# Performance work log

Measured on AMD Instinct MI355X. Metric: run time of the kernel, lower is better.

Reference implementation:

```python
"""One inference step (DEPTH layers) of a hybrid decoder: parallel dilated sliding-window attention (ALiBi) and RWKV-7 time mixing on a shared RMS-normalised input, merged by per-channel sigmoid gates, followed by a squared-ReLU MLP and a final RMSNorm.

Inputs:
  x_prompt (BATCH, SEQ, D_MODEL), x_sample (DEC_BATCH, DEC_SEQ, D_MODEL)
  cache_kv_w128  (DEPTH, DEC_BATCH, min(128, PAST_LEN),  2, HG, HEAD_DIM)   last window rows of k/v, group (128,1)
  cache_kv_w512  (DEPTH, DEC_BATCH, min(512, PAST_LEN),  2, HG, HEAD_DIM)   group (512,4)
  cache_kv_w2048 (DEPTH, DEC_BATCH, min(2048, PAST_LEN), 2, HG, HEAD_DIM)   group (2048,16)
  state_wkv   (DEPTH, DEC_BATCH, RWKV_HEADS, RWKV_N, RWKV_N)  RWKV-7 matrix state S[v, k]
  state_shift (DEPTH, DEC_BATCH, SHIFT_WIDTH)  previous token's projected RWKV columns (token shift)
  then the weights.
Returns the tuple
  (y_prompt (BATCH,SEQ,D), y_sample (DEC_BATCH,DEC_SEQ,D),
   kv128_p (DEPTH,BATCH,min(128,SEQ),2,HG,HEAD_DIM), kv512_p (..min(512,SEQ)..), kv2048_p (..min(2048,SEQ)..),
   wkv_p (DEPTH,BATCH,RWKV_HEADS,RWKV_N,RWKV_N), shift_p (DEPTH,BATCH,SHIFT_WIDTH),
   kv128_s (DEPTH,DEC_BATCH,DEC_SEQ,2,HG,HEAD_DIM), kv512_s, kv2048_s (same shape),
   wkv_s (DEPTH,DEC_BATCH,RWKV_HEADS,RWKV_N,RWKV_N), shift_s (DEPTH,DEC_BATCH,SHIFT_WIDTH)).
kv*_p are the last window rows the prompt leaves behind; kv*_s are the DEC_SEQ new rows to append to each window buffer.
"""
import jax, jax.numpy as jnp
from jax import lax

D_MODEL = 1024
BATCH = 8
SEQ = 2048
DEPTH = 1
DEC_BATCH = 32
DEC_SEQ = 1
PAST_LEN = 16384

HEAD_DIM = 64
ATTN_GROUPS = ((128, 1), (512, 4), (2048, 16))
N_GROUPS = 3
HG = 4
N_ATTN_HEADS = N_GROUPS * HG
ATTN_WIDTH = N_ATTN_HEADS * HEAD_DIM
ATTN_OUT_WIDTH = HG * HEAD_DIM
BAND = 128
RWKV_N = 64
RWKV_WIDTH = D_MODEL // 2
RWKV_HEADS = RWKV_WIDTH // RWKV_N
DECAY_LORA = 64
AAA_LORA = 64
GATE_LORA = 128
SHIFT_WIDTH = 3 * RWKV_WIDTH + DECAY_LORA + AAA_LORA + GATE_LORA
D_FF = 4 * D_MODEL
IN_WIDTH = 3 * ATTN_WIDTH + SHIFT_WIDTH + 2 * D_MODEL
NORM_EPS = 1e-6
GN_EPS = 64e-5
NEG_INF = -1e30


def rms_norm(x, g):
    xf = x.astype(jnp.float32)
    y = xf * lax.rsqrt(jnp.mean(xf * xf, axis=-1, keepdims=True) + NORM_EPS)
    return (y * g.astype(jnp.float32)).astype(x.dtype)


def alibi_slopes():
    h = jnp.arange(1, N_ATTN_HEADS + 1, dtype=jnp.float32)
    return jnp.exp2(-8.0 * h / N_ATTN_HEADS)


def dilated_attn_prompt(q, k, v, dil, slopes):
    """q,k,v (B,S,H,Dh). Query t reads t, t-dil, ..., t-BAND*dil (>=0). Residue classes mod dil
    are gathered by stride, then a banded block pattern (current + previous 128-block) is used.
    Returns out (B,S,H,Dh) f32 and log-sum-exp (B,S,H) f32."""
    B, S, H, Dh = q.shape
    f32 = jnp.float32
    span = dil * BAND
    Sp = -(-S // span) * span
    L = Sp // dil
    nb = L // BAND

    def to_blocks(t):
        t = jnp.pad(t.astype(f32), ((0, 0), (0, Sp - S), (0, 0), (0, 0)))
        t = t.reshape(B, L, dil, H, Dh).transpose(0, 2, 1, 3, 4)
        return t.reshape(B, dil, nb, BAND, H, Dh)

    def with_prev(t):
        prev = jnp.concatenate([jnp.zeros_like(t[:, :, :1]), t[:, :, :-1]], axis=2)
        return jnp.concatenate([prev, t], axis=3)

    qb, kb, vb = to_blocks(q), to_blocks(k), to_blocks(v)
    k2, v2 = with_prev(kb), with_prev(vb)
    s = jnp.einsum('brnqhd,brnkhd->brnhqk', qb, k2) * (HEAD_DIM ** -0.5)
    qi = jnp.arange(BAND)[:, None]
    kj = jnp.arange(2 * BAND)[None, :]
    delta = BAND + qi - kj
    band = (delta >= 0) & (delta <= BAND)
    valid = band[None] & ((jnp.arange(nb)[:, None, None] > 0) | (kj[None] >= BAND))
    bias = -slopes[:, None, None] * (delta * dil).astype(f32)[None]
    s = jnp.where(valid[None, None, :, None], s + bias, NEG_INF)
    lse = jax.nn.logsumexp(s, axis=-1)
    p = jnp.exp(s - lse[..., None])
    o = jnp.einsum('brnhqk,brnkhd->brnqhd', p, v2)
    o = o.reshape(B, dil, L, H, Dh).transpose(0, 2, 1, 3, 4).reshape(B, Sp, H, Dh)[:, :S]
    lse = lse.transpose(0, 1, 2, 4, 3).reshape(B, dil, L, H).transpose(0, 2, 1, 3).reshape(B, Sp, H)[:, :S]
    return o, lse


def dilated_attn_sample(q, k_new, v_new, kv_buf, dil, slopes):
    """q,k_new,v_new (B,T,H,Dh); kv_buf (B,Lb,2,H,Dh) holds positions PAST_LEN-Lb..PAST_LEN-1.
    Keys at strides of dil gathered from [buffer ; new rows]."""
    B, T, H, Dh = q.shape
    f32 = jnp.float32
    Lb = kv_buf.shape[1]
    k_all = jnp.concatenate([kv_buf[:, :, 0].astype(f32), k_new.astype(f32)], axis=1)
    v_all = jnp.concatenate([kv_buf[:, :, 1].astype(f32), v_new.astype(f32)], axis=1)
    m = jnp.arange(BAND + 1)
    idx = Lb + jnp.arange(T)[:, None] - dil * m[None, :]
    valid = idx >= 0
    idx = jnp.maximum(idx, 0)
    kg = k_all[:, idx]
    vg = v_all[:, idx]
    s = jnp.einsum('bthd,btmhd->bthm', q.astype(f32), kg) * (HEAD_DIM ** -0.5)
    s = s - slopes[None, None, :, None] * (m * dil).astype(f32)[None, None, None, :]
    s = jnp.where(valid[None, :, None, :], s, NEG_INF)
    lse = jax.nn.logsumexp(s, axis=-1)
    p = jnp.exp(s - lse[..., None])
    o = jnp.einsum('bthm,btmhd->bthd', p, vg)
    return o, lse


def wkv_scan(r, decay, k, v, a_vec, b_vec, S0):
    """Per-token RWKV-7 recurrence. Inputs (B,T,H,N) f32, S0 (B,H,N,N) indexed [v, k].
    S_t = S_{t-1} diag(w_t) + (S_{t-1} a_t) b_t^T + v_t k_t^T ;  y_t = S_t r_t."""
    def step(S, inp):
        r_t, w_t, k_t, v_t, a_t, b_t = inp
        sa = jnp.einsum('bhvk,bhk->bhv', S, a_t)
        S = S * w_t[:, :, None, :] + sa[..., None] * b_t[:, :, None, :] + v_t[..., None] * k_t[:, :, None, :]
        y = jnp.einsum('bhvk,bhk->bhv', S, r_t)
        return S, y
    xs = tuple(t.transpose(1, 0, 2, 3) for t in (r, decay, k, v, a_vec, b_vec))
    S, ys = lax.scan(step, S0.astype(jnp.float32), xs)
    return ys.transpose(1, 0, 2, 3), S


def rwkv_mix(zb, S0, w):
    """zb (B,T,SHIFT_WIDTH): token-shifted RWKV columns of the combined projection."""
    B, T, _ = zb.shape
    H, N, R = RWKV_HEADS, RWKV_N, RWKV_WIDTH
    zf = zb.astype(jnp.float32)
    r, k, v, zw, za, zg = jnp.split(zf, [R, 2 * R, 3 * R, 3 * R + DECAY_LORA, 3 * R + DECAY_LORA + AAA_LORA], axis=-1)
    w_log = -jax.nn.softplus(-(w['w0'] + jnp.tanh(zw) @ w['w_lora_up'])) - 0.5
    decay = jnp.exp(-jnp.exp(w_log))
    a = jax.nn.sigmoid(w['a0'] + za @ w['a_lora_up'])
    g = jax.nn.sigmoid(zg) @ w['g_lora_up']
    kk = (k * w['k_k']).reshape(B, T, H, N)
    kk = kk / jnp.maximum(jnp.sqrt(jnp.sum(kk * kk, axis=-1, keepdims=True)), 1e-12)
    k = k * (1.0 + (a - 1.0) * w['k_a'])
    hd = lambda t: t.reshape(B, T, H, N)
    r_h, k_h, v_h, a_h, d_h = hd(r), hd(k), hd(v), hd(a), hd(decay)
    y, S = wkv_scan(r_h, d_h, k_h, v_h, -kk, kk * a_h, S0)
    mu = jnp.mean(y, axis=-1, keepdims=True)
    var = jnp.mean(jnp.square(y - mu), axis=-1, keepdims=True)
    yn = ((y - mu) * lax.rsqrt(var + GN_EPS)).reshape(B, T, R) * w['gn_g'] + w['gn_b']
    bonus = (jnp.sum(r_h * k_h * w['r_k'], axis=-1, keepdims=True) * v_h).reshape(B, T, R)
    return ((yn + bonus) * g).astype(zb.dtype), S


def block(x, kv_bufs, S0, shift_prev, w):
    """One trunk layer. kv_bufs None -> prompt (fresh sequences); else tuple of window buffers."""
    B, T, _ = x.shape
    h = rms_norm(x, w['norm1_g'])
    z = h @ w['w_in']
    za, zb, zg = jnp.split(z, [3 * ATTN_WIDTH, 3 * ATTN_WIDTH + SHIFT_WIDTH], axis=-1)
    q, k, v = [t.reshape(B, T, N_ATTN_HEADS, HEAD_DIM) for t in jnp.split(za, 3, axis=-1)]
    slopes = alibi_slopes()
    outs, lses, kv_new = [], [], []
    for gi, (win, dil) in enumerate(ATTN_GROUPS):
        sl = slice(gi * HG, (gi + 1) * HG)
        qg, kg, vg = q[:, :, sl], k[:, :, sl], v[:, :, sl]
        if kv_bufs is None:
            o, l = dilated_attn_prompt(qg, kg, vg, dil, slopes[sl])
            rows = min(win, T)
            kv_new.append(jnp.stack([kg[:, T - rows:], vg[:, T - rows:]], axis=2))
        else:
            o, l = dilated_attn_sample(qg, kg, vg, kv_bufs[gi], dil, slopes[sl])
            kv_new.append(jnp.stack([kg, vg], axis=2))
        outs.append(o)
        lses.append(l)
    wts = jax.nn.softmax(jnp.stack(lses), axis=0)
    attn = jnp.sum(wts[..., None] * jnp.stack(outs), axis=0).reshape(B, T, ATTN_OUT_WIDTH).astype(x.dtype)
    z_prev = jnp.concatenate([shift_prev[:, None].astype(zb.dtype), zb[:, :-1]], axis=1)
    zb_mix = zb + (z_prev - zb) * w['mu_shift']
    rwkv, S = rwkv_mix(zb_mix, S0, w)
    gate = jax.nn.sigmoid((zg + w['b_gate']).astype(jnp.float32))
    gate_a, gate_b = gate[..., :D_MODEL], gate[..., D_MODEL:]
    merged = gate_a * (attn @ w['w_proj_a']) + gate_b * (rwkv @ w['w_proj_b'])
    x = x + merged.astype(x.dtype) @ w['w_out']
    hm = rms_norm(x, w['norm2_g'])
    x = x + jnp.square(jax.nn.relu(hm @ w['w_up'])) @ w['w_down']
    return x, kv_new[0], kv_new[1], kv_new[2], S, zb[:, -1]


def setup_inputs(seed: int = 0) -> dict:
    key = jax.random.key(seed)
    ks = list(jax.random.split(key, 40))
    f32 = jnp.float32

    def nrm(i, shape, scale):
        return scale * jax.random.normal(ks[i], shape, f32)

    def unif(i, shape, lo, hi):
        return jax.random.uniform(ks[i], shape, f32, lo, hi)

    Dd = DEPTH
    buf = lambda win: min(win, PAST_LEN)
    return {
        "x_prompt": nrm(0, (BATCH, SEQ, D_MODEL), 1.0),
        "x_sample": nrm(1, (DEC_BATCH, DEC_SEQ, D_MODEL), 1.0),
        "cache_kv_w128": nrm(2, (Dd, DEC_BATCH, buf(128), 2, HG, HEAD_DIM), 1.0),
        "cache_kv_w512": nrm(3, (Dd, DEC_BATCH, buf(512), 2, HG, HEAD_DIM), 1.0),
        "cache_kv_w2048": nrm(4, (Dd, DEC_BATCH, buf(2048), 2, HG, HEAD_DIM), 1.0),
        "state_wkv": nrm(5, (Dd, DEC_BATCH, RWKV_HEADS, RWKV_N, RWKV_N), 0.3),
        "state_shift": nrm(6, (Dd, DEC_BATCH, SHIFT_WIDTH), 1.0),
        "norm1_g": 1.0 + nrm(7, (Dd, D_MODEL), 0.05),
        "w_in": nrm(8, (Dd, D_MODEL, IN_WIDTH), D_MODEL ** -0.5),
        "b_gate": nrm(9, (Dd, 2 * D_MODEL), 0.1),
        "mu_shift": unif(10, (Dd, SHIFT_WIDTH), 0.0, 1.0),
        "w0": unif(11, (Dd, RWKV_WIDTH), -6.0, -0.5),
        "w_lora_up": nrm(12, (Dd, DECAY_LORA, RWKV_WIDTH), DECAY_LORA ** -0.5),
        "a0": nrm(13, (Dd, RWKV_WIDTH), 0.5),
        "a_lora_up": nrm(14, (Dd, AAA_LORA, RWKV_WIDTH), AAA_LORA ** -0.5),
        "g_lora_up": nrm(15, (Dd, GATE_LORA, RWKV_WIDTH), GATE_LORA ** -0.5),
        "k_k": 0.85 + nrm(16, (Dd, RWKV_WIDTH), 0.05),
        "k_a": 1.0 + nrm(17, (Dd, RWKV_WIDTH), 0.05),
        "r_k": nrm(18, (Dd, RWKV_HEADS, RWKV_N), 0.3),
        "gn_g": 1.0 + nrm(19, (Dd, RWKV_WIDTH), 0.05),
        "gn_b": nrm(20, (Dd, RWKV_WIDTH), 0.02),
        "w_proj_a": nrm(21, (Dd, ATTN_OUT_WIDTH, D_MODEL), ATTN_OUT_WIDTH ** -0.5),
        "w_proj_b": nrm(22, (Dd, RWKV_WIDTH, D_MODEL), RWKV_WIDTH ** -0.5),
        "w_out": nrm(23, (Dd, D_MODEL, D_MODEL), D_MODEL ** -0.5),
        "norm2_g": 1.0 + nrm(24, (Dd, D_MODEL), 0.05),
        "w_up": nrm(25, (Dd, D_MODEL, D_FF), D_MODEL ** -0.5),
        "w_down": nrm(26, (Dd, D_FF, D_MODEL), D_FF ** -0.5),
        "normf_g": 1.0 + nrm(27, (D_MODEL,), 0.05),
    }


def reference(x_prompt, x_sample, cache_kv_w128, cache_kv_w512, cache_kv_w2048, state_wkv, state_shift,
              norm1_g, w_in, b_gate, mu_shift, w0, w_lora_up, a0, a_lora_up, g_lora_up, k_k, k_a, r_k,
              gn_g, gn_b, w_proj_a, w_proj_b, w_out, norm2_g, w_up, w_down, normf_g):
    B = x_prompt.shape[0]
    xp, xs = x_prompt, x_sample
    per_p, per_s = [], []
    for l in range(DEPTH):
        w = dict(norm1_g=norm1_g[l], w_in=w_in[l], b_gate=b_gate[l], mu_shift=mu_shift[l], w0=w0[l],
                 w_lora_up=w_lora_up[l], a0=a0[l], a_lora_up=a_lora_up[l], g_lora_up=g_lora_up[l],
                 k_k=k_k[l], k_a=k_a[l], r_k=r_k[l], gn_g=gn_g[l], gn_b=gn_b[l], w_proj_a=w_proj_a[l],
                 w_proj_b=w_proj_b[l], w_out=w_out[l], norm2_g=norm2_g[l], w_up=w_up[l], w_down=w_down[l])
        S0p = jnp.zeros((B, RWKV_HEADS, RWKV_N, RWKV_N), jnp.float32)
        sh0p = jnp.zeros((B, SHIFT_WIDTH), xp.dtype)
        out_p = block(xp, None, S0p, sh0p, w)
        xp = out_p[0]
        per_p.append(out_p[1:])
        out_s = block(xs, (cache_kv_w128[l], cache_kv_w512[l], cache_kv_w2048[l]), state_wkv[l], state_shift[l], w)
        xs = out_s[0]
        per_s.append(out_s[1:])
    y_prompt = rms_norm(xp, normf_g)
    y_sample = rms_norm(xs, normf_g)
    kv128_p = jnp.stack([e[0] for e in per_p])
    kv512_p = jnp.stack([e[1] for e in per_p])
    kv2048_p = jnp.stack([e[2] for e in per_p])
    wkv_p = jnp.stack([e[3] for e in per_p])
    shift_p = jnp.stack([e[4] for e in per_p])
    kv128_s = jnp.stack([e[0] for e in per_s])
    kv512_s = jnp.stack([e[1] for e in per_s])
    kv2048_s = jnp.stack([e[2] for e in per_s])
    wkv_s = jnp.stack([e[3] for e in per_s])
    shift_s = jnp.stack([e[4] for e in per_s])
    return (y_prompt, y_sample, kv128_p, kv512_p, kv2048_p, wkv_p, shift_p, kv128_s, kv512_s, kv2048_s, wkv_s, shift_s)
```

## Files before the change

### kernel.hip

```cpp
#include <hip/hip_runtime.h>
#include <hip/hip_cooperative_groups.h>
#include <cstdio>
#include <cstdint>
namespace cg = cooperative_groups;
namespace pg8 {
#define PG8_LAS __attribute__((address_space(3)))
typedef unsigned short bf16_t;
typedef short bf16x8 __attribute__((ext_vector_type(8)));
typedef float f32x4 __attribute__((ext_vector_type(4)));
typedef unsigned u32x4 __attribute__((ext_vector_type(4)));
constexpr int BM = 256, BK = 64, HALF = 128, HTB = HALF * BK * 2  , STAGE_BYTES = 8 * HTB, NXCD = 8, WGM = 8;

__host__ __device__ __forceinline__ int lds_byte(int r, int c) { const int st = (r >> 4) * 2 + (c >> 5), rr = r & 15, cc = c & 31, ob = rr * 64 + cc * 2; return st * 1024 + (ob ^ (((ob >> 9) & 1) << 5)); }
__host__ __device__ __forceinline__ void stage_rc(int b, int& R, int& C) { const int st = b / 1024, sb = b % 1024, swz = sb ^ (((sb >> 9) & 1) << 5); R = (st >> 1) * 16 + swz / 64; C = (st & 1) * 32 + (swz % 64) / 2; }
__host__ __device__ __forceinline__ int perm32(int rho) { const int n = rho >> 4, i = rho & 15; return 8 * (i >> 2) + 4 * n + (i & 3); }

struct Unit { int pm, pn; };
struct Gemm { const bf16_t* A; const bf16_t* Bt; int M, N, K; };

struct StaticOrder {
    int nM, nN, nwg, G, c;
    __host__ __device__ void init(int M, int N, int G_, int c_) { nM = M / BM; nN = N / BM; nwg = nM * nN; G = G_; c = c_; }
    __host__ __device__ bool next(int i, Unit& u) const {
        const long L = (long)i * G + c; if (L >= nwg) return false;
        int wgid = (int)L; { const int q = nwg / NXCD, r = nwg % NXCD, xcd = wgid % NXCD, off = wgid / NXCD; wgid = (xcd < r ? xcd * (q + 1) : r * (q + 1) + (xcd - r) * q) + off; }
        const int nig = WGM * nN, gid = wgid / nig, fm = gid * WGM, gsz = (nM - fm) < WGM ? (nM - fm) : WGM;
        u.pm = fm + ((wgid % nig) % gsz); u.pn = (wgid % nig) / gsz; return true;
    }
    __device__ __forceinline__ void a_ready(const Unit&) const {}
    __device__ __forceinline__ void done(const Unit&) const {}
};

__device__ __forceinline__ unsigned cvt_pk_bf16(float lo, float hi) { unsigned r; asm volatile("v_cvt_pk_bf16_f32 %0, %1, %2" : "=v"(r) : "v"(lo), "v"(hi)); return r; }
template <class Epi, class Sched, bool ALIGN_EPI = false, bool SP2 = false>
__device__ __forceinline__ void gemm_phase(PG8_LAS unsigned char* lds, const Gemm g, const Sched& S, const Epi& E) {
    const int tid = threadIdx.x, wid = __builtin_amdgcn_readfirstlane(tid >> 6), lane = tid & 63, wr = wid >> 2, wc = wid & 3, fr = lane & 15, fq = lane >> 4;
    const int K = g.K, nt = K / BK;
    unsigned voffA[2], voffB[2];
#pragma unroll
    for (int i = 0; i < 2; ++i) { int R, C; stage_rc(tid * 16 + i * 8192, R, C); const int Rb = Epi::PERM ? ((R & ~31) + perm32(R & 31)) : R;
        voffA[i] = (unsigned)(R * K + C) * 2u; voffB[i] = (unsigned)(Rb * K + C) * 2u; }
    const size_t kstep = (size_t)(BK * 2);
    const size_t hstep = (size_t)HALF * K * 2;
    const size_t tstep = 2 * hstep;
    const unsigned ldsw = (unsigned)wid * 1024u;
    const int aoff = lds_byte(wr * 64 + fr, fq * 8), boff = lds_byte(wc * 32 + fr, fq * 8);
#define PG8_SA(b, h) (((b) * 2 + (h)) * HTB)
#define PG8_SB(b, h) ((4 + (b) * 2 + (h)) * HTB)
#define PG8_STAGE(bufoff, gbase, voff) do { _Pragma("unroll") for (int _i = 0; _i < 2; ++_i) \
        __builtin_amdgcn_global_load_lds((const unsigned*)((const char*)(gbase) + (voff)[_i]), (PG8_LAS unsigned*)(lds + (bufoff) + ldsw + _i * 8192), 16, 0, 0); } while (0)
#define PG8_LDA(dst, b, h) do { _Pragma("unroll") for (int m = 0; m < 4; ++m) _Pragma("unroll") for (int k = 0; k < 2; ++k) dst[m][k] = *(const PG8_LAS bf16x8*)(lds + PG8_SA(b, h) + aoff + m * 2048 + k * 1024); } while (0)
#define PG8_LDB(dst, b, h) do { _Pragma("unroll") for (int n = 0; n < 2; ++n) _Pragma("unroll") for (int k = 0; k < 2; ++k) dst[n][k] = *(const PG8_LAS bf16x8*)(lds + PG8_SB(b, h) + boff + n * 2048 + k * 1024); } while (0)
#define PG8_MMA(ai, bj, At, Bt) do { __builtin_amdgcn_s_setprio(1); _Pragma("unroll") for (int m = 0; m < 4; ++m) _Pragma("unroll") for (int n = 0; n < 2; ++n) _Pragma("unroll") for (int k = 0; k < 2; ++k) \
        acc[ai][bj][m][n] = __builtin_amdgcn_mfma_f32_16x16x32_bf16(Bt[n][k], At[m][k], acc[ai][bj][m][n], 0, 0, 0); __builtin_amdgcn_s_setprio(0); } while (0)
#define PG8_WAIT_V(n) asm volatile("s_waitcnt vmcnt(" #n ")" ::: "memory")
#define PG8_WAIT_L(n) asm volatile("s_waitcnt lgkmcnt(" #n ")" ::: "memory")
#define PG8_BAR __builtin_amdgcn_s_barrier()
#define PG8_SCHED __builtin_amdgcn_sched_barrier(0)
    Unit cur, nxt; int ui = 0;
    if (!S.next(0, cur)) return;
    f32x4 acc[2][2][4][2];
#pragma unroll
    for (int a = 0; a < 2; ++a)
#pragma unroll
        for (int b = 0; b < 2; ++b)
#pragma unroll
            for (int m = 0; m < 4; ++m)
#pragma unroll
                for (int n = 0; n < 2; ++n) acc[a][b][m][n] = (f32x4){0.f, 0.f, 0.f, 0.f};
    bf16x8 At[4][2], B0[2][2], B1[2][2];
    const char* cA = (const char*)g.A + (size_t)cur.pm * tstep; const char* cB = (const char*)g.Bt + (size_t)cur.pn * tstep;
    S.a_ready(cur);
    if constexpr (SP2) {
        PG8_STAGE(PG8_SB(0, 0), cB, voffB); PG8_STAGE(PG8_SB(0, 1), cB + hstep, voffB); PG8_STAGE(PG8_SA(0, 0), cA, voffA); PG8_STAGE(PG8_SA(0, 1), cA + hstep, voffA);
        if (wr == 1) PG8_BAR;
        PG8_WAIT_V(2); PG8_BAR;
        PG8_STAGE(PG8_SB(1, 0), cB + kstep, voffB); PG8_STAGE(PG8_SA(1, 0), cA + kstep, voffA); PG8_STAGE(PG8_SB(1, 1), cB + hstep + kstep, voffB);
        PG8_WAIT_V(6); PG8_BAR;
    } else {
        PG8_STAGE(PG8_SB(0, 0), cB, voffB); PG8_STAGE(PG8_SA(0, 0), cA, voffA); PG8_STAGE(PG8_SB(0, 1), cB + hstep, voffB); PG8_STAGE(PG8_SA(0, 1), cA + hstep, voffA);
        if (wr == 1) PG8_BAR;
        PG8_WAIT_V(4); PG8_BAR;
        PG8_STAGE(PG8_SB(1, 0), cB + kstep, voffB); PG8_STAGE(PG8_SA(1, 0), cA + kstep, voffA); PG8_STAGE(PG8_SB(1, 1), cB + hstep + kstep, voffB);
        PG8_WAIT_V(6); PG8_BAR;
    }
    for (;;) {
        const bool has_next = S.next(ui + 1, nxt);
        const char* nA = has_next ? (const char*)g.A + (size_t)nxt.pm * tstep : cA; const char* nB = has_next ? (const char*)g.Bt + (size_t)nxt.pn * tstep : cB;
        for (int t = 0; t < nt; t += 2) {
            const bool last = (t == nt - 2);
            const char* a1 = cA + (size_t)(t + 1) * kstep;
            const char* a2 = last ? nA : cA + (size_t)(t + 2) * kstep; const char* b2 = last ? nB : cB + (size_t)(t + 2) * kstep;
            const char* a3 = a2 + kstep; const char* b3 = b2 + kstep;
            if (last && has_next) S.a_ready(nxt);
            if constexpr (SP2) {
            PG8_LDB(B0, 0, 0); PG8_LDB(B1, 0, 1); PG8_SCHED; PG8_LDA(At, 0, 0); PG8_STAGE(PG8_SA(1, 1), a1 + hstep, voffA);
            PG8_WAIT_V(8); PG8_WAIT_L(0); PG8_BAR; PG8_MMA(0, 0, At, B0); PG8_MMA(0, 1, At, B1); PG8_BAR; PG8_SCHED;
            PG8_LDA(At, 0, 1); PG8_STAGE(PG8_SB(0, 0), b2, voffB); PG8_STAGE(PG8_SB(0, 1), b2 + hstep, voffB); PG8_STAGE(PG8_SA(0, 0), a2, voffA);
            PG8_WAIT_V(8); PG8_WAIT_L(0); PG8_BAR; PG8_MMA(1, 0, At, B0); PG8_MMA(1, 1, At, B1); PG8_BAR; PG8_SCHED;
            PG8_LDB(B0, 1, 0); PG8_LDB(B1, 1, 1); PG8_SCHED; PG8_LDA(At, 1, 0); PG8_STAGE(PG8_SA(0, 1), a2 + hstep, voffA);
            PG8_WAIT_V(8); PG8_WAIT_L(0); PG8_BAR; PG8_MMA(0, 0, At, B0); PG8_MMA(0, 1, At, B1); PG8_BAR; PG8_SCHED;
            PG8_LDA(At, 1, 1); PG8_STAGE(PG8_SB(1, 0), b3, voffB); PG8_STAGE(PG8_SB(1, 1), b3 + hstep, voffB); PG8_STAGE(PG8_SA(1, 0), a3, voffA);
            PG8_WAIT_V(8); PG8_WAIT_L(0); PG8_BAR; PG8_MMA(1, 0, At, B0); PG8_MMA(1, 1, At, B1); PG8_BAR; PG8_SCHED;
            } else {
            PG8_LDB(B0, 0, 0); PG8_SCHED; PG8_LDA(At, 0, 0); PG8_STAGE(PG8_SA(1, 1), a1 + hstep, voffA);
            PG8_WAIT_L(8); PG8_BAR; PG8_WAIT_L(0); PG8_MMA(0, 0, At, B0); PG8_BAR; PG8_SCHED;
            PG8_LDB(B1, 0, 1); PG8_STAGE(PG8_SB(0, 0), b2, voffB);
            PG8_BAR; PG8_WAIT_L(0); PG8_MMA(0, 1, At, B1); PG8_BAR;
            PG8_LDA(At, 0, 1); PG8_STAGE(PG8_SA(0, 0), a2, voffA);
            PG8_BAR; PG8_WAIT_L(0); PG8_MMA(1, 0, At, B0); PG8_BAR; PG8_SCHED;
            PG8_STAGE(PG8_SB(0, 1), b2 + hstep, voffB);
            PG8_WAIT_V(6); PG8_BAR; PG8_MMA(1, 1, At, B1); PG8_BAR;
            PG8_LDB(B0, 1, 0); PG8_SCHED; PG8_LDA(At, 1, 0); PG8_STAGE(PG8_SA(0, 1), a2 + hstep, voffA);
            PG8_WAIT_L(8); PG8_BAR; PG8_WAIT_L(0); PG8_MMA(0, 0, At, B0); PG8_BAR; PG8_SCHED;
            PG8_LDB(B1, 1, 1); PG8_STAGE(PG8_SB(1, 0), b3, voffB);
            PG8_BAR; PG8_WAIT_L(0); PG8_MMA(0, 1, At, B1); PG8_BAR;
            PG8_LDA(At, 1, 1); PG8_STAGE(PG8_SA(1, 0), a3, voffA);
            PG8_BAR; PG8_WAIT_L(0); PG8_MMA(1, 0, At, B0); PG8_BAR; PG8_SCHED;
            PG8_STAGE(PG8_SB(1, 1), b3 + hstep, voffB);
            PG8_WAIT_V(6); PG8_BAR; PG8_MMA(1, 1, At, B1); PG8_BAR;
            }
        }
        if constexpr (ALIGN_EPI) { if (wr == 0) PG8_BAR; }
        if constexpr (!Epi::AFTER_DRAIN) { E(acc, cur, wr, wc, fr, fq); S.done(cur); }
        if (!has_next) break;
#pragma unroll
        for (int a = 0; a < 2; ++a)
#pragma unroll
            for (int b = 0; b < 2; ++b)
#pragma unroll
                for (int m = 0; m < 4; ++m)
#pragma unroll
                    for (int n = 0; n < 2; ++n) acc[a][b][m][n] = (f32x4){0.f, 0.f, 0.f, 0.f};
        cur = nxt; cA = nA; cB = nB; ++ui;
        if constexpr (ALIGN_EPI) { if (wr == 1) PG8_BAR; }
    }
    PG8_WAIT_V(0);
    if constexpr (!ALIGN_EPI) { if (wr == 0) PG8_BAR; }
    PG8_BAR;
    if constexpr (Epi::AFTER_DRAIN) { E.fused(acc, cur, wr, wc, fr, fq, lds, wid, lane); S.done(cur); }
#undef PG8_SA
#undef PG8_SB
#undef PG8_STAGE
#undef PG8_LDA
#undef PG8_LDB
#undef PG8_MMA
#undef PG8_WAIT_V
#undef PG8_WAIT_L
#undef PG8_BAR
#undef PG8_SCHED
}
}

#ifndef PROBE_PREP
#define PROBE_PREP 1
#endif
#ifndef PROBE_SEQ
#define PROBE_SEQ 1
#endif
#ifndef PROBE_ATTN
#define PROBE_ATTN 1
#endif
#ifndef MK_USE_CG
#define MK_USE_CG 1
#endif
namespace mk {
using pg8::bf16_t; using pg8::bf16x8; using pg8::f32x4; using pg8::u32x4; using pg8::Unit; using pg8::cvt_pk_bf16;
typedef unsigned u32x2 __attribute__((ext_vector_type(2)));
typedef float f32x16 __attribute__((ext_vector_type(16)));
#define LAS __attribute__((address_space(3)))

constexpr int T_ = 2048, NB_ = 8, M_ = NB_ * T_, MS_ = 32, D_ = 1024, NIN_ = 6144, FF_ = 4096;
constexpr int QKVW = 2304, ZBW = 1792, GTW = 2048;
constexpr float NORM_EPS = 1e-6f, GN_EPS = 64e-5f;
constexpr size_t O_Y = 0, O_YS = O_Y + (size_t)M_ * D_, O_KV128P = O_YS + (size_t)MS_ * D_, O_KV512P = O_KV128P + (size_t)NB_ * 128 * 512,
                 O_KV2048P = O_KV512P + (size_t)NB_ * 512 * 512, O_WKVP = O_KV2048P + (size_t)NB_ * 2048 * 512, O_SHIFTP = O_WKVP + (size_t)NB_ * 8 * 4096,
                 O_KV128S = O_SHIFTP + (size_t)NB_ * ZBW, O_KV512S = O_KV128S + (size_t)MS_ * 512, O_KV2048S = O_KV512S + (size_t)MS_ * 512,
                 O_WKVS = O_KV2048S + (size_t)MS_ * 512, O_SHIFTS = O_WKVS + (size_t)MS_ * 8 * 4096, O_END = O_SHIFTS + (size_t)MS_ * ZBW;
constexpr size_t MiB = 1u << 20, KiB = 1u << 10;
constexpr size_t WS_CTL = 0, CTL_ZERO_BYTES = 1 * MiB;
constexpr size_t CTL_SS1 = 64 * KiB, CTL_SS1S = 128 * KiB, CTL_SS2 = 192 * KiB, CTL_SS2S = 256 * KiB, CTL_BAR = 512 * KiB;
constexpr size_t WS_WIN = 2 * MiB, WS_WA = 14 * MiB, WS_WB = 14 * MiB + 512 * KiB, WS_WO = 16 * MiB, WS_WUP = 18 * MiB, WS_WDN = 26 * MiB;
constexpr size_t WS_WL = 34 * MiB, WS_AL = WS_WL + 64 * KiB, WS_GL = WS_WL + 128 * KiB;
constexpr size_t WS_SMALL = 35 * MiB;
constexpr size_t SM_H1S = 0, SM_ZS = 64 * KiB, SM_ATTS = 832 * KiB, SM_RWS = 848 * KiB, SM_MGS = 880 * KiB, SM_X1GS = 944 * KiB, SM_US = 1024 * KiB;
constexpr size_t WS_H1 = 38 * MiB, WS_QKV = 70 * MiB, WS_ZB = 142 * MiB, WS_U = 70 * MiB, WS_GATE = 198 * MiB, WS_OG = 262 * MiB, WS_LSE = 286 * MiB,
                 WS_Y = 287 * MiB, WS_G = 319 * MiB, WS_BON = 351 * MiB, WS_TMP = 287 * MiB, WS_REC = 383 * MiB, WS_ATT = 383 * MiB, WS_RW = 391 * MiB, WS_MG = 407 * MiB, WS_END = 481 * MiB;
constexpr int RING_BYTES = 131072, MISC_OFF = RING_BYTES + 320, LDS_BYTES = 147456;

__device__ __forceinline__ float bf2f(unsigned short h) { return __builtin_bit_cast(float, (unsigned)h << 16); }
__device__ __forceinline__ unsigned f2bf(float f) { unsigned u = __builtin_bit_cast(unsigned, f); return (u + 0x7fffu + ((u >> 16) & 1u)) >> 16; }
__device__ __forceinline__ unsigned pk2(float lo, float hi) { return f2bf(lo) | (f2bf(hi) << 16); }
__device__ __forceinline__ float sigm(float x) { return __builtin_amdgcn_rcpf(1.f + __expf(-x)); }
__device__ __forceinline__ float tanh_fast(float x) { return 1.f - 2.f * __builtin_amdgcn_rcpf(1.f + __expf(2.f * x)); }
__device__ __forceinline__ void store8bf(bf16_t* p, f32x4 v0, f32x4 v1) { u32x4 w; w.x = cvt_pk_bf16(v0[0], v0[1]); w.y = cvt_pk_bf16(v0[2], v0[3]); w.z = cvt_pk_bf16(v1[0], v1[1]); w.w = cvt_pk_bf16(v1[2], v1[3]); *(u32x4*)p = w; }
__device__ __forceinline__ void store4bf(bf16_t* p, f32x4 v) { u32x2 w; w.x = cvt_pk_bf16(v[0], v[1]); w.y = cvt_pk_bf16(v[2], v[3]); *(u32x2*)p = w; }
__device__ __forceinline__ f32x4 load4bf(const bf16_t* p) { const u32x2 w = *(const u32x2*)p; f32x4 r; r[0] = __builtin_bit_cast(float, w.x << 16); r[1] = __builtin_bit_cast(float, w.x & 0xffff0000u); r[2] = __builtin_bit_cast(float, w.y << 16); r[3] = __builtin_bit_cast(float, w.y & 0xffff0000u); return r; }
template <int CTRL> __device__ __forceinline__ float dppf(float v) { return __builtin_bit_cast(float, __builtin_amdgcn_update_dpp(0, __builtin_bit_cast(int, v), CTRL, 0xF, 0xF, true)); }
__device__ __forceinline__ float red16(float v) { v += dppf<0xB1>(v); v += dppf<0x4E>(v); v += dppf<0x141>(v); v += dppf<0x140>(v); return v; }
__device__ __forceinline__ float red8(float v) { v += dppf<0xB1>(v); v += dppf<0x4E>(v); v += dppf<0x141>(v); return v; }
__device__ __forceinline__ float wave_sum(float v) {
#pragma unroll
    for (int o = 1; o < 64; o <<= 1) v += __shfl_xor(v, o);
    return v;
}
__device__ __forceinline__ float wave_max(float v) {
#pragma unroll
    for (int o = 1; o < 64; o <<= 1) v = fmaxf(v, __shfl_xor(v, o));
    return v;
}

#define XB_TMO      128
#define XB_XCNT(j)  (256  + 64 * (j))
#define XB_XSUB(j)  (1280 + 64 * (j))
#define XB_XGEN(j)  (2304 + 64 * (j))
#define XB_TOP      3328
#define XB_TOPGEN   3392
#define XCD_BAR_WORDS 3456
#define XB_SPIN_CAP (1u << 18)

__device__ __forceinline__ unsigned xb_ld(unsigned* p)              { return __hip_atomic_load(p, __ATOMIC_RELAXED, __HIP_MEMORY_SCOPE_AGENT); }
__device__ __forceinline__ unsigned xb_add(unsigned* p, unsigned v) { return __hip_atomic_fetch_add(p, v, __ATOMIC_RELAXED, __HIP_MEMORY_SCOPE_AGENT); }
__device__ __forceinline__ unsigned xb_xcc_id() { return (unsigned)__builtin_amdgcn_s_getreg((3 << 11) | 20) & 0xFu; }
#define XB_SPIN(cond, bar) do { unsigned _sp = 0; while (cond) { __builtin_amdgcn_s_sleep(1); \
    if ((++_sp & 255u) == 0u) { if (xb_ld(&(bar)[XB_TMO])) break; if (_sp > XB_SPIN_CAP) { atomicAdd(&(bar)[XB_TMO], 1u); break; } } } } while (0)

struct XcdBarrier {
    unsigned* bar; unsigned x;
    volatile LAS unsigned* st;
};

__device__ __forceinline__ XcdBarrier xcd_barrier_post(unsigned* bar, volatile LAS unsigned* st) {
    XcdBarrier b; b.bar = bar; b.x = xb_xcc_id(); b.st = st;
    if (threadIdx.x == 0) (void)xb_add(&bar[XB_XCNT(b.x)], 1u);
    return b;
}
__device__ __forceinline__ void xcd_barrier_complete(unsigned* bar, unsigned x, unsigned& nloc, unsigned& nx) {
    const unsigned G = gridDim.x * gridDim.y * gridDim.z;
    unsigned sum, cnt, mine, sp = 0u;
    for (;;) {
        sum = 0u; cnt = 0u; mine = 0u;
#pragma unroll
        for (unsigned j = 0; j < 16; ++j) { const unsigned c = xb_ld(&bar[XB_XCNT(j)]); sum += c; cnt += (c > 0u) ? 1u : 0u; mine = (j == x) ? c : mine; }
        if (sum == G) break;
        __builtin_amdgcn_s_sleep(1);
        if ((++sp & 255u) == 0u) { if (xb_ld(&bar[XB_TMO])) break; if (sp > XB_SPIN_CAP) { atomicAdd(&bar[XB_TMO], 1u); break; } }
    }
    nloc = mine > 0u ? mine : 1u; nx = cnt > 0u ? cnt : 1u;
}

__device__ __forceinline__ void xcd_barrier(const XcdBarrier& b) {
    asm volatile("s_waitcnt vmcnt(0)" ::: "memory");
    __syncthreads();
    if (threadIdx.x == 0) {
        unsigned* bar = b.bar;
        __builtin_amdgcn_s_waitcnt(0);
        unsigned nloc = b.st[0], nx = b.st[1];
        if (nloc == 0u) { xcd_barrier_complete(bar, b.x, nloc, nx); b.st[0] = nloc; b.st[1] = nx; }
        const unsigned old = xb_add(&bar[XB_XSUB(b.x)], 1u);
        const unsigned gen = old / nloc;
        if (old + 1u == (gen + 1u) * nloc) {
            __builtin_amdgcn_fence(__ATOMIC_RELEASE, "agent");
            asm volatile("s_waitcnt vmcnt(0)" ::: "memory");
            const unsigned og = xb_add(&bar[XB_TOP], 1u);
            const unsigned tg = og / nx;
            if (og + 1u == (tg + 1u) * nx) xb_add(&bar[XB_TOPGEN], 1u);
            else XB_SPIN(xb_ld(&bar[XB_TOPGEN]) == tg, bar);
            __builtin_amdgcn_fence(__ATOMIC_ACQUIRE, "agent");
            xb_add(&bar[XB_XGEN(b.x)], 1u);
            asm volatile("s_waitcnt vmcnt(0)" ::: "memory");
        } else {
            XB_SPIN(xb_ld(&bar[XB_XGEN(b.x)]) == gen, bar);
            __builtin_amdgcn_fence(__ATOMIC_ACQUIRE, "agent");
            asm volatile("s_waitcnt vmcnt(0)" ::: "memory");
        }
    }
    __syncthreads();
}

struct EpiZ {
    static constexpr bool PERM = true, AFTER_DRAIN = false;
    bf16_t* QKV; bf16_t* ZB; bf16_t* GATE; const float* b_gate; float* out;
    __device__ __forceinline__ void operator()(const f32x4 (&acc)[2][2][4][2], const Unit& u, int wr, int wc, int fr, int fq) const {
        const int pn = u.pn;
#pragma unroll
        for (int ai = 0; ai < 2; ++ai)
#pragma unroll
            for (int m = 0; m < 4; ++m) {
                const int row = u.pm * 256 + ai * 128 + wr * 64 + m * 16 + fr; const int b = row >> 11, t = row & 2047;
#pragma unroll
                for (int bj = 0; bj < 2; ++bj) {
                    const int col = pn * 256 + bj * 128 + wc * 32 + 8 * fq;
                    const f32x4 v0 = acc[ai][bj][m][0], v1 = acc[ai][bj][m][1];
                    if (pn < 9) {
                        store8bf(QKV + (size_t)row * QKVW + col, v0, v1);
                        if (col >= 768) {
                            const int kvsel = col >= 1536 ? 1 : 0; const int cc = col - 768 - kvsel * 768; const int head = cc >> 6, g = head >> 2, hs = head & 3, d = cc & 63;
                            const int rows_g = 128 << (2 * g); const int j = t - (T_ - rows_g);
                            if (j >= 0) { float* dst = out + (g == 0 ? O_KV128P : (g == 1 ? O_KV512P : O_KV2048P)) + ((size_t)(b * rows_g + j) * 2 + kvsel) * 256 + hs * 64 + d; *(f32x4*)dst = v0; *(f32x4*)(dst + 4) = v1; }
                        }
                    } else if (pn < 16) {
                        const int c = col - QKVW; store8bf(ZB + (size_t)row * ZBW + c, v0, v1);
                        if (t == T_ - 1) { float* dst = out + O_SHIFTP + (size_t)b * ZBW + c; *(f32x4*)dst = v0; *(f32x4*)(dst + 4) = v1; }
                    } else {
                        const int c = col - 4096; const f32x4 b0 = *(const f32x4*)(b_gate + c), b1 = *(const f32x4*)(b_gate + c + 4); f32x4 g0, g1;
#pragma unroll
                        for (int e = 0; e < 4; ++e) { g0[e] = sigm(v0[e] + b0[e]); g1[e] = sigm(v1[e] + b1[e]); }
                        store8bf(GATE + (size_t)row * GTW + c, g0, g1);
                    }
                }
            }
    }
};
struct EpiPA {
    static constexpr bool PERM = false, AFTER_DRAIN = false;
    const bf16_t* GATE; float* TMP;
    __device__ __forceinline__ void operator()(const f32x4 (&acc)[2][2][4][2], const Unit& u, int wr, int wc, int fr, int fq) const {
#pragma unroll
        for (int ai = 0; ai < 2; ++ai)
#pragma unroll
            for (int m = 0; m < 4; ++m) { const int row = u.pm * 256 + ai * 128 + wr * 64 + m * 16 + fr;
#pragma unroll
                for (int bj = 0; bj < 2; ++bj)
#pragma unroll
                    for (int n = 0; n < 2; ++n) { const int col = u.pn * 256 + bj * 128 + wc * 32 + 16 * n + 4 * fq;
                        const f32x4 ga = load4bf(GATE + (size_t)row * GTW + col); *(f32x4*)(TMP + (size_t)row * D_ + col) = ga * acc[ai][bj][m][n]; }
                asm volatile("" ::: "memory"); }
    }
};
struct EpiPB {
    static constexpr bool PERM = false, AFTER_DRAIN = false;
    const bf16_t* GATE; const float* TMP; bf16_t* MG;
    __device__ __forceinline__ void operator()(const f32x4 (&acc)[2][2][4][2], const Unit& u, int wr, int wc, int fr, int fq) const {
#pragma unroll
        for (int ai = 0; ai < 2; ++ai)
#pragma unroll
            for (int m = 0; m < 4; ++m) { const int row = u.pm * 256 + ai * 128 + wr * 64 + m * 16 + fr;
#pragma unroll
                for (int bj = 0; bj < 2; ++bj)
#pragma unroll
                    for (int n = 0; n < 2; ++n) { const int col = u.pn * 256 + bj * 128 + wc * 32 + 16 * n + 4 * fq;
                        const f32x4 gb = load4bf(GATE + (size_t)row * GTW + D_ + col); const f32x4 t = *(const f32x4*)(TMP + (size_t)row * D_ + col);
                        store4bf(MG + (size_t)row * D_ + col, t + gb * acc[ai][bj][m][n]); }
                asm volatile("" ::: "memory"); }
    }
};
template <bool WRITE_XG> struct EpiRes {
    static constexpr bool PERM = false, AFTER_DRAIN = false;
    const float* xin; float* xo; bf16_t* XG; const float* g; float* SS;
    __device__ __forceinline__ void operator()(const f32x4 (&acc)[2][2][4][2], const Unit& u, int wr, int wc, int fr, int fq) const {
#pragma unroll
        for (int ai = 0; ai < 2; ++ai)
#pragma unroll
            for (int m = 0; m < 4; ++m) { const int row = u.pm * 256 + ai * 128 + wr * 64 + m * 16 + fr; float ss = 0.f;
#pragma unroll
                for (int bj = 0; bj < 2; ++bj)
#pragma unroll
                    for (int n = 0; n < 2; ++n) { const int col = u.pn * 256 + bj * 128 + wc * 32 + 16 * n + 4 * fq;
                        const f32x4 x1 = *(const f32x4*)(xin + (size_t)row * D_ + col) + acc[ai][bj][m][n];
                        *(f32x4*)(xo + (size_t)row * D_ + col) = x1; ss += (x1[0] * x1[0] + x1[1] * x1[1]) + (x1[2] * x1[2] + x1[3] * x1[3]);
                        if (WRITE_XG) { const f32x4 gg = *(const f32x4*)(g + col); store4bf(XG + (size_t)row * D_ + col, x1 * gg); } }
                ss += __shfl_xor(ss, 16); ss += __shfl_xor(ss, 32);
                if (fq == 0) atomicAdd(SS + row, ss);
                asm volatile("" ::: "memory"); }
    }
};
struct EpiUp {
    static constexpr bool PERM = true, AFTER_DRAIN = false;
    const float* SS; bf16_t* U;
    __device__ __forceinline__ void operator()(const f32x4 (&acc)[2][2][4][2], const Unit& u, int wr, int wc, int fr, int fq) const {
#pragma unroll
        for (int ai = 0; ai < 2; ++ai)
#pragma unroll
            for (int m = 0; m < 4; ++m) { const int row = u.pm * 256 + ai * 128 + wr * 64 + m * 16 + fr; const float rs = rsqrtf(SS[row] * (1.f / D_) + NORM_EPS);
#pragma unroll
                for (int bj = 0; bj < 2; ++bj) { const int col = u.pn * 256 + bj * 128 + wc * 32 + 8 * fq; f32x4 v0 = acc[ai][bj][m][0] * rs, v1 = acc[ai][bj][m][1] * rs;
#pragma unroll
                    for (int e = 0; e < 4; ++e) { const float a = fmaxf(v0[e], 0.f), b = fmaxf(v1[e], 0.f); v0[e] = a * a; v1[e] = b * b; }
                    store8bf(U + (size_t)row * FF_ + col, v0, v1); } }
    }
};

struct SP { float* ZS; const float* b_gate; float* out; const float* xs; const float* g2; bf16_t* MGS; bf16_t* X1GS; bf16_t* US; float* SS1S; float* SS2S; };
template <int MODE> __device__ __forceinline__ void sample_gemm(LAS unsigned char* lds, const bf16_t* A1, int K1, const bf16_t* B1, const bf16_t* A2, int K2, const bf16_t* B2, int N, const SP p) {
    const int tid = threadIdx.x, wid = tid >> 6, lane = tid & 63, r = lane & 31, hh = lane >> 5;
    LAS float* P = (LAS float*)lds;
    for (int tile = blockIdx.x; tile < N / 32; tile += gridDim.x) {
        const int n0 = tile * 32;
        f32x16 acc1, acc2;
#pragma unroll
        for (int i = 0; i < 16; ++i) { acc1[i] = 0.f; acc2[i] = 0.f; }
        { const int kw = K1 / 8; const bf16_t* ap = A1 + (size_t)r * K1 + wid * kw + 8 * hh; const bf16_t* bp = B1 + (size_t)(n0 + r) * K1 + wid * kw + 8 * hh;
#pragma unroll 4
          for (int k = 0; k < kw; k += 16) { const bf16x8 a = *(const bf16x8*)(ap + k), b = *(const bf16x8*)(bp + k); acc1 = __builtin_amdgcn_mfma_f32_32x32x16_bf16(a, b, acc1, 0, 0, 0); } }
        if (K2 > 0) { const int kw = K2 / 8; const bf16_t* ap = A2 + (size_t)r * K2 + wid * kw + 8 * hh; const bf16_t* bp = B2 + (size_t)(n0 + r) * K2 + wid * kw + 8 * hh;
#pragma unroll 4
          for (int k = 0; k < kw; k += 16) { const bf16x8 a = *(const bf16x8*)(ap + k), b = *(const bf16x8*)(bp + k); acc2 = __builtin_amdgcn_mfma_f32_32x32x16_bf16(a, b, acc2, 0, 0, 0); } }
#pragma unroll
        for (int reg = 0; reg < 16; ++reg) { const int row = (reg & 3) + 8 * (reg >> 2) + 4 * hh; P[wid * 1024 + row * 32 + r] = acc1[reg]; if (K2 > 0) P[8192 + wid * 1024 + row * 32 + r] = acc2[reg]; }
        __syncthreads();
        const int row = tid >> 4, c2 = (tid & 15) * 2, col = n0 + c2;
        float s1a = 0.f, s1b = 0.f, s2a = 0.f, s2b = 0.f;
#pragma unroll
        for (int w = 0; w < 8; ++w) { s1a += P[w * 1024 + row * 32 + c2]; s1b += P[w * 1024 + row * 32 + c2 + 1]; if (K2 > 0) { s2a += P[8192 + w * 1024 + row * 32 + c2]; s2b += P[8192 + w * 1024 + row * 32 + c2 + 1]; } }
        if (MODE == 0) {
            p.ZS[(size_t)row * NIN_ + col] = s1a; p.ZS[(size_t)row * NIN_ + col + 1] = s1b;
            if (col >= 768 && col < QKVW) { const int kvsel = col >= 1536 ? 1 : 0; const int cc = col - 768 - kvsel * 768; const int head = cc >> 6, g = head >> 2, hs = head & 3, d = cc & 63;
                float* dst = p.out + (g == 0 ? O_KV128S : (g == 1 ? O_KV512S : O_KV2048S)) + ((size_t)row * 2 + kvsel) * 256 + hs * 64 + d; dst[0] = s1a; dst[1] = s1b; }
            else if (col >= QKVW && col < 4096) { float* dst = p.out + O_SHIFTS + (size_t)row * ZBW + (col - QKVW); dst[0] = s1a; dst[1] = s1b; }
        } else if (MODE == 1) {
            const float* zg = p.ZS + (size_t)row * NIN_ + 4096;
            const float ga0 = sigm(zg[col] + p.b_gate[col]), ga1 = sigm(zg[col + 1] + p.b_gate[col + 1]), gb0 = sigm(zg[D_ + col] + p.b_gate[D_ + col]), gb1 = sigm(zg[D_ + col + 1] + p.b_gate[D_ + col + 1]);
            *(unsigned*)(p.MGS + (size_t)row * D_ + col) = pk2(ga0 * s1a + gb0 * s2a, ga1 * s1b + gb1 * s2b);
        } else if (MODE == 2 || MODE == 4) {
            const float* xin = (MODE == 2) ? p.xs : (p.out + O_YS); float* xo = p.out + O_YS;
            const float x0 = xin[(size_t)row * D_ + col] + s1a, x1 = xin[(size_t)row * D_ + col + 1] + s1b;
            xo[(size_t)row * D_ + col] = x0; xo[(size_t)row * D_ + col + 1] = x1;
            if (MODE == 2) *(unsigned*)(p.X1GS + (size_t)row * D_ + col) = pk2(x0 * p.g2[col], x1 * p.g2[col + 1]);
            float ss = x0 * x0 + x1 * x1; ss = red16(ss);
            if ((tid & 15) == 0) atomicAdd((MODE == 2 ? p.SS1S : p.SS2S) + row, ss);
        } else if (MODE == 3) {
            const float rs = rsqrtf(p.SS1S[row] * (1.f / D_) + NORM_EPS); const float a = fmaxf(rs * s1a, 0.f), b = fmaxf(rs * s1b, 0.f);
            *(unsigned*)(p.US + (size_t)row * FF_ + col) = pk2(a * a, b * b);
        }
        __syncthreads();
    }
}

__device__ __forceinline__ void p0_transpose_item(const float* W, int K, int N, bf16_t* WT, LAS float* scr, int item, int lane) {
    const int nblk = N / 32, kb = item / nblk, nb = item % nblk, k0 = 64 * kb, n0 = 32 * nb;
#pragma unroll 8
    for (int i = 0; i < 32; ++i) { const int kk = 2 * i + (lane >> 5); scr[kk * 33 + (lane & 31)] = W[(size_t)(k0 + kk) * N + n0 + (lane & 31)]; }
    asm volatile("s_waitcnt lgkmcnt(0)" ::: "memory");
    const int c = lane & 7;
#pragma unroll
    for (int j = 0; j < 4; ++j) { const int n = (lane >> 3) + 8 * j; const LAS float* s = scr + (8 * c) * 33 + n;
        u32x4 o; o.x = pk2(s[0 * 33], s[1 * 33]); o.y = pk2(s[2 * 33], s[3 * 33]); o.z = pk2(s[4 * 33], s[5 * 33]); o.w = pk2(s[6 * 33], s[7 * 33]);
        *(u32x4*)(WT + (size_t)(n0 + n) * K + k0 + 8 * c) = o; }
    asm volatile("s_waitcnt lgkmcnt(0)" ::: "memory");
}
__device__ __forceinline__ void rms_row_to_bf16(const float* xrow, const float* g, bf16_t* orow, int lane) {
    f32x4 v[4]; float s = 0.f;
#pragma unroll
    for (int j = 0; j < 4; ++j) { v[j] = *((const f32x4*)xrow + lane + 64 * j); s += (v[j][0] * v[j][0] + v[j][1] * v[j][1]) + (v[j][2] * v[j][2] + v[j][3] * v[j][3]); }
    const float rs = rsqrtf(wave_sum(s) * (1.f / D_) + NORM_EPS);
#pragma unroll
    for (int j = 0; j < 4; ++j) { const f32x4 gg = *((const f32x4*)g + lane + 64 * j); store4bf(orow + 4 * (lane + 64 * j), v[j] * rs * gg); }
}

constexpr int AT_KS = 0, AT_VT = 36864, AT_PS = 72704;
__device__ __forceinline__ void attn_unit(LAS unsigned char* lds, int item, const bf16_t* QKV, bf16_t* OG, float* LSE) {
    int tid_ = threadIdx.x; asm volatile("" : "+v"(tid_));
    const int tid = tid_, wid = __builtin_amdgcn_readfirstlane(tid >> 6), lane = tid & 63, fr = lane & 15, fq = lane >> 4;
    const int blk = item & 15, hs = (item >> 4) & 3, g = (item >> 6) % 3, b = item / 192;
    const int dsh = 2 * g, dil = 1 << dsh, nbk = 16 >> dsh, r = blk / nbk, n = blk % nbk, h = g * 4 + hs;
    const float slope = exp2f(-8.0f * (float)(h + 1) / 12.0f);
    const bf16_t* base = QKV + (size_t)b * T_ * QKVW;
    LAS unsigned char* Ks = lds + AT_KS; LAS unsigned char* Vt = lds + AT_VT; LAS unsigned char* Ps = lds + AT_PS + wid * (16 * 336);
#pragma unroll
    for (int i = 0; i < 4; ++i) { const int c = tid + 512 * i, row = c >> 3, part = c & 7; const int e = (n - 1) * 128 + row;
        u32x4 v = (u32x4){0u, 0u, 0u, 0u}; if (e >= 0) v = *(const u32x4*)(base + (size_t)((e << dsh) + r) * QKVW + 768 + h * 64 + part * 8);
        *(LAS u32x4*)(Ks + row * 144 + part * 16) = v; }
#pragma unroll
    for (int i = 0; i < 4; ++i) { const int key = tid & 255, part = (tid >> 8) + 2 * i; const int e = (n - 1) * 128 + key;
        u32x4 v = (u32x4){0u, 0u, 0u, 0u}; if (e >= 0) v = *(const u32x4*)(base + (size_t)((e << dsh) + r) * QKVW + 1536 + h * 64 + part * 8);
        LAS unsigned short* dst = (LAS unsigned short*)(Vt + (part * 8) * 560 + key * 2);
        dst[0 * 280] = (unsigned short)(v.x & 0xffff); dst[1 * 280] = (unsigned short)(v.x >> 16); dst[2 * 280] = (unsigned short)(v.y & 0xffff); dst[3 * 280] = (unsigned short)(v.y >> 16);
        dst[4 * 280] = (unsigned short)(v.z & 0xffff); dst[5 * 280] = (unsigned short)(v.z >> 16); dst[6 * 280] = (unsigned short)(v.w & 0xffff); dst[7 * 280] = (unsigned short)(v.w >> 16); }
    for (int idx = tid; idx < 64 * 12; idx += 512) { const int d = idx / 12, k2 = idx % 12; *(LAS unsigned*)(Vt + d * 560 + (256 + 2 * k2) * 2) = 0u; }
    const int qi = 16 * wid + fr; const int tq = ((n * 128 + qi) << dsh) + r;
    const bf16x8 qa0 = *(const bf16x8*)(base + (size_t)tq * QKVW + h * 64 + 8 * fq), qa1 = *(const bf16x8*)(base + (size_t)tq * QKVW + h * 64 + 32 + 8 * fq);
    __syncthreads();
    f32x4 s[10];
    float mx[4] = {-3.0e38f, -3.0e38f, -3.0e38f, -3.0e38f};
#pragma unroll
    for (int jt = 0; jt < 10; ++jt) {
        const int jtile = wid + jt; f32x4 a = (f32x4){0.f, 0.f, 0.f, 0.f};
        if (jtile < 16) {
            const bf16x8 k0 = *(const LAS bf16x8*)(Ks + (jtile * 16 + fr) * 144 + fq * 16), k1 = *(const LAS bf16x8*)(Ks + (jtile * 16 + fr) * 144 + 64 + fq * 16);
            a = __builtin_amdgcn_mfma_f32_16x16x32_bf16(qa0, k0, a, 0, 0, 0); a = __builtin_amdgcn_mfma_f32_16x16x32_bf16(qa1, k1, a, 0, 0, 0);
        }
        const int j = jtile * 16 + fr;
#pragma unroll
        for (int e = 0; e < 4; ++e) { const int i = 16 * wid + 4 * fq + e; const int delta = 128 + i - j;
            const bool valid = (jtile < 16) && (delta >= 0) && (delta <= 128) && (n > 0 || j >= 128);
            const float sc = valid ? (a[e] * 0.125f - slope * (float)(delta << dsh)) : -1.0e30f; a[e] = sc; mx[e] = fmaxf(mx[e], sc); }
        s[jt] = a;
    }
    float lsum[4];
#pragma unroll
    for (int e = 0; e < 4; ++e) { float m = mx[e]; m = fmaxf(m, __shfl_xor(m, 1)); m = fmaxf(m, __shfl_xor(m, 2)); m = fmaxf(m, __shfl_xor(m, 4)); m = fmaxf(m, __shfl_xor(m, 8)); mx[e] = m; lsum[e] = 0.f; }
#pragma unroll
    for (int jt = 0; jt < 10; ++jt)
#pragma unroll
        for (int e = 0; e < 4; ++e) { const float p = __expf(s[jt][e] - mx[e]); lsum[e] += p; *(LAS unsigned short*)(Ps + (4 * fq + e) * 336 + (jt * 16 + fr) * 2) = (unsigned short)f2bf(p); }
#pragma unroll
    for (int e = 0; e < 4; ++e) { float l = lsum[e]; l += __shfl_xor(l, 1); l += __shfl_xor(l, 2); l += __shfl_xor(l, 4); l += __shfl_xor(l, 8); lsum[e] = l; }
    asm volatile("s_waitcnt lgkmcnt(0)" ::: "memory");
    f32x4 o[4];
#pragma unroll
    for (int nt = 0; nt < 4; ++nt) o[nt] = (f32x4){0.f, 0.f, 0.f, 0.f};
#pragma unroll
    for (int ks = 0; ks < 5; ++ks) {
        const bf16x8 pa = *(const LAS bf16x8*)(Ps + fr * 336 + (32 * ks + 8 * fq) * 2);
#pragma unroll
        for (int nt = 0; nt < 4; ++nt) { const bf16x8 vb = *(const LAS bf16x8*)(Vt + (nt * 16 + fr) * 560 + (16 * wid + 32 * ks + 8 * fq) * 2); o[nt] = __builtin_amdgcn_mfma_f32_16x16x32_bf16(pa, vb, o[nt], 0, 0, 0); }
    }
#pragma unroll
    for (int e = 0; e < 4; ++e) { const int i = 16 * wid + 4 * fq + e; const int t = ((n * 128 + i) << dsh) + r; const size_t row = (size_t)b * T_ + t; const float inv = 1.f / lsum[e];
#pragma unroll
        for (int nt = 0; nt < 4; ++nt) OG[row * 768 + h * 64 + nt * 16 + fr] = (bf16_t)f2bf(o[nt][e] * inv);
        if (fr == 0) LSE[row * 12 + h] = mx[e] + __logf(lsum[e]); }
    __syncthreads();
}

__device__ __forceinline__ void sample_attn(LAS unsigned char* lds, int b, const float* ZS, const float* c128, const float* c512, const float* c2048, bf16_t* ATTS) {
    const int tid = threadIdx.x, wid = tid >> 6, lane = tid & 63;
    LAS float* qs = (LAS float*)lds;
    LAS float* sc = qs + 256;
    LAS float* og = sc + 4 * 132;
    LAS float* ls = og + 768;
    LAS float* lsm = ls + 12;
    const float* z = ZS + (size_t)b * NIN_;
    for (int g = 0; g < 3; ++g) {
        const int dsh = 2 * g, Lb = 128 << dsh; const float* cache = g == 0 ? c128 : (g == 1 ? c512 : c2048);
        const float* cb = cache + (size_t)b * Lb * 512;
        if (tid < 256) qs[tid] = z[g * 256 + tid];
        __syncthreads();
        { const int hs = tid >> 7, mi = tid & 127, m = mi + 1; const float slope = exp2f(-8.0f * (float)(g * 4 + hs + 1) / 12.0f);
          const float* kr = cb + (size_t)(Lb - (m << dsh)) * 512 + hs * 64; float d = 0.f;
#pragma unroll
          for (int i = 0; i < 16; ++i) { const f32x4 kv = *(const f32x4*)(kr + 4 * i); const f32x4 qv = *(const LAS f32x4*)(qs + hs * 64 + 4 * i); d += (kv[0] * qv[0] + kv[1] * qv[1]) + (kv[2] * qv[2] + kv[3] * qv[3]); }
          sc[hs * 132 + m] = d * 0.125f - slope * (float)(m << dsh);
          if (mi == 0) { const float* kn = z + 768 + (g * 4 + hs) * 64; float d0 = 0.f; for (int i = 0; i < 64; ++i) d0 += kn[i] * qs[hs * 64 + i]; sc[hs * 132] = d0 * 0.125f; } }
        __syncthreads();
        if (wid < 4) { const int hs = wid; float v0 = sc[hs * 132 + lane], v1 = sc[hs * 132 + 64 + lane], v2 = lane == 0 ? sc[hs * 132 + 128] : -3.0e38f;
            const float mxx = wave_max(fmaxf(fmaxf(v0, v1), v2)); const float p0 = __expf(v0 - mxx), p1 = __expf(v1 - mxx), p2 = lane == 0 ? __expf(v2 - mxx) : 0.f;
            const float l = wave_sum(p0 + p1 + p2); sc[hs * 132 + lane] = p0; sc[hs * 132 + 64 + lane] = p1; if (lane == 0) { sc[hs * 132 + 128] = p2; ls[g * 4 + hs] = mxx + __logf(l); lsm[hs] = l; } }
        __syncthreads();
        { const int hs = tid >> 7, d = (tid >> 1) & 63, half = tid & 1; float acc = 0.f;
          const int m0 = half ? 65 : 0, m1 = half ? 129 : 65;
          for (int m = m0; m < m1; ++m) { const float vv = (m == 0) ? z[1536 + (g * 4 + hs) * 64 + d] : cb[(size_t)(Lb - (m << dsh)) * 512 + 256 + hs * 64 + d]; acc += sc[hs * 132 + m] * vv; }
          acc += __shfl_xor(acc, 1);
          if (half == 0) og[(g * 4 + hs) * 64 + d] = acc / lsm[hs]; }
        __syncthreads();
    }
    if (tid < 256) { const int hs = tid >> 6, d = tid & 63; const float l0 = ls[hs], l1 = ls[4 + hs], l2 = ls[8 + hs]; const float mm = fmaxf(l0, fmaxf(l1, l2));
        const float w0 = __expf(l0 - mm), w1 = __expf(l1 - mm), w2 = __expf(l2 - mm); const float inv = 1.f / (w0 + w1 + w2);
        ATTS[(size_t)b * 256 + tid] = (bf16_t)f2bf((w0 * og[hs * 64 + d] + w1 * og[(4 + hs) * 64 + d] + w2 * og[(8 + hs) * 64 + d]) * inv); }
    __syncthreads();
}

struct RwW { const float *mu, *w0, *a0, *k_k, *k_a, *r_k, *gn_g, *gn_b, *wl, *al, *gl; };
__device__ __forceinline__ float decay_of(float w0c, float wl) { const float x = -(w0c + wl); const float sp = fmaxf(x, 0.f) + __logf(1.f + __expf(-fabsf(x))); return __expf(-__expf(-sp - 0.5f)); }

__device__ __forceinline__ void sample_rwkv(LAS unsigned char* lds, int item, const float* ZS, const float* state_wkv, const float* state_shift, const RwW w, float* out, bf16_t* RWS) {
    const int tid = threadIdx.x, wid = tid >> 6, lane = tid & 63; const int b = item >> 3, h = item & 7;
    LAS float* xr = (LAS float*)lds; LAS float* xk = xr + 64; LAS float* xv = xk + 64; LAS float* lw = xv + 64; LAS float* la = lw + 64; LAS float* lg = la + 64;
    LAS float* pw = lg + 128; LAS float* pa = pw + 64; LAS float* pg = pa + 64;
    LAS float* sR = pg + 64; LAS float* sW = sR + 64; LAS float* sK = sW + 64; LAS float* sV = sK + 64; LAS float* sA = sV + 64; LAS float* sB = sA + 64; LAS float* sG = sB + 64; LAS float* sY = sG + 64; LAS float* sC = sY + 64;
    const float* zb = ZS + (size_t)b * NIN_ + QKVW; const float* pv = state_shift + (size_t)b * ZBW;
    if (tid < 448) { int col; if (tid < 192) col = (tid >> 6) * 512 + h * 64 + (tid & 63); else col = 1536 + (tid - 192);
        const float cur = zb[col], prv = pv[col]; const float mx = cur + (prv - cur) * w.mu[col];
        if (tid < 64) xr[tid] = mx; else if (tid < 128) xk[tid - 64] = mx; else if (tid < 192) xv[tid - 128] = mx; else if (tid < 256) lw[tid - 192] = tanhf(mx); else if (tid < 320) la[tid - 256] = mx; else lg[tid - 320] = sigm(mx); }
    __syncthreads();
    if (tid < 192) { const int which = tid >> 6, nn = tid & 63, c = h * 64 + nn; float acc = 0.f;
        if (which == 0) { for (int j = 0; j < 64; ++j) acc += lw[j] * w.wl[j * 512 + c]; pw[nn] = acc; }
        else if (which == 1) { for (int j = 0; j < 64; ++j) acc += la[j] * w.al[j * 512 + c]; pa[nn] = acc; }
        else { for (int j = 0; j < 128; ++j) acc += lg[j] * w.gl[j * 512 + c]; pg[nn] = acc; } }
    __syncthreads();
    if (wid == 0) { const int c = h * 64 + lane; const float r = xr[lane], k = xk[lane], v = xv[lane];
        const float dec = decay_of(w.w0[c], pw[lane]); const float a = sigm(w.a0[c] + pa[lane]);
        const float kkr = k * w.k_k[c]; const float nrm = fmaxf(sqrtf(wave_sum(kkr * kkr)), 1e-12f); const float kk = kkr / nrm;
        const float kp = k * (1.f + (a - 1.f) * w.k_a[c]); const float cs = wave_sum(r * kp * w.r_k[c]);
        sR[lane] = r; sW[lane] = dec; sK[lane] = kp; sV[lane] = v; sA[lane] = -kk; sB[lane] = kk * a; sG[lane] = pg[lane]; if (lane == 0) sC[0] = cs; }
    __syncthreads();
    { const int row = tid >> 3, kq = tid & 7; const float* S0 = state_wkv + ((size_t)(b * 8 + h) * 64 + row) * 64 + 8 * kq; float s[8];
      const f32x4 s0 = *(const f32x4*)S0, s1 = *(const f32x4*)(S0 + 4); s[0] = s0[0]; s[1] = s0[1]; s[2] = s0[2]; s[3] = s0[3]; s[4] = s1[0]; s[5] = s1[1]; s[6] = s1[2]; s[7] = s1[3];
      float dot = 0.f;
#pragma unroll
      for (int i = 0; i < 8; ++i) dot += s[i] * sA[8 * kq + i];
      const float sa = red8(dot); const float vv = sV[row]; float yp = 0.f;
#pragma unroll
      for (int i = 0; i < 8; ++i) { s[i] = s[i] * sW[8 * kq + i] + sa * sB[8 * kq + i] + vv * sK[8 * kq + i]; yp += s[i] * sR[8 * kq + i]; }
      const float y = red8(yp); float* So = out + O_WKVS + ((size_t)(b * 8 + h) * 64 + row) * 64 + 8 * kq;
      *(f32x4*)So = (f32x4){s[0], s[1], s[2], s[3]}; *(f32x4*)(So + 4) = (f32x4){s[4], s[5], s[6], s[7]};
      if (kq == 0) sY[row] = y; }
    __syncthreads();
    if (wid == 0) { const int c = h * 64 + lane; const float y = sY[lane]; const float mu = wave_sum(y) * (1.f / 64.f); const float dv = y - mu; const float var = wave_sum(dv * dv) * (1.f / 64.f);
        const float yn = dv * rsqrtf(var + GN_EPS) * w.gn_g[c] + w.gn_b[c]; RWS[(size_t)b * 512 + c] = (bf16_t)f2bf((yn + sC[0] * sV[lane]) * sG[lane]); }
    __syncthreads();
}

constexpr int RC_P = 0, RC_P2 = 2048, RC_Q = 4096, RC_Q2 = 5120, RC_BK = 6144, RC_VT = 10240, RC_DC = 12288, RC_BYTES = 12544;
constexpr int PS = 68;
constexpr int PR_XR = 0, PR_XK = 8704, PR_XV = 17408, PR_PW = 26112, PR_PA = 34816, PR_PG = 43520, PR_LW = 52224, PR_LA = 56832, PR_LG = 61440, PR_GM = 70144, PR_TM = 80384, PR_PP = 82944, PR_QQ = 91648;
struct PrepLd { u32x2 c[7], p[7]; };
__device__ __forceinline__ f32x4 ub4(u32x2 w) { f32x4 r; r[0] = __builtin_bit_cast(float, w.x << 16); r[1] = __builtin_bit_cast(float, w.x & 0xffff0000u); r[2] = __builtin_bit_cast(float, w.y << 16); r[3] = __builtin_bit_cast(float, w.y & 0xffff0000u); return r; }
__device__ __forceinline__ void prep_load(PrepLd& ld, int item, const bf16_t* ZB) {
    const int tid = threadIdx.x, tt = tid >> 4, q = tid & 15; const int bh = item >> 6, c32 = item & 63, b = bh >> 3, h = bh & 7, t = c32 * 32 + tt, c0 = h * 64 + 4 * q;
    const bf16_t* cur = ZB + ((size_t)b * T_ + t) * ZBW; const bf16_t* prv = cur - ZBW; const bool hp = t > 0; const u32x2 z = (u32x2){0u, 0u};
    ld.c[0] = *(const u32x2*)(cur + c0); ld.c[1] = *(const u32x2*)(cur + 512 + c0); ld.c[2] = *(const u32x2*)(cur + 1024 + c0); ld.c[3] = *(const u32x2*)(cur + 1536 + 4 * q); ld.c[4] = *(const u32x2*)(cur + 1600 + 4 * q); ld.c[5] = *(const u32x2*)(cur + 1664 + 8 * q); ld.c[6] = *(const u32x2*)(cur + 1668 + 8 * q);
    ld.p[0] = hp ? *(const u32x2*)(prv + c0) : z; ld.p[1] = hp ? *(const u32x2*)(prv + 512 + c0) : z; ld.p[2] = hp ? *(const u32x2*)(prv + 1024 + c0) : z; ld.p[3] = hp ? *(const u32x2*)(prv + 1536 + 4 * q) : z; ld.p[4] = hp ? *(const u32x2*)(prv + 1600 + 4 * q) : z;
    ld.p[5] = hp ? *(const u32x2*)(prv + 1664 + 8 * q) : z; ld.p[6] = hp ? *(const u32x2*)(prv + 1668 + 8 * q) : z;
}
__device__ __forceinline__ void prep_item(LAS unsigned char* lds, int item, int next_item, PrepLd& ld, const bf16_t* ZB, const RwW w, const bf16_t* WlT, const bf16_t* AlT, const bf16_t* GlT, float* G, float* BON, unsigned char* REC) {
    int tid_ = threadIdx.x; asm volatile("" : "+v"(tid_));
    const int tid = tid_, wid = __builtin_amdgcn_readfirstlane(tid >> 6), lane = tid & 63, fr = lane & 15, fq = lane >> 4;
    const int bh = item >> 6, c32 = item & 63, b = bh >> 3, h = bh & 7, t0 = c32 * 32;
    LAS float* XR = (LAS float*)(lds + PR_XR); LAS float* XK = (LAS float*)(lds + PR_XK); LAS float* XV = (LAS float*)(lds + PR_XV);
    LAS float* PW = (LAS float*)(lds + PR_PW); LAS float* PA = (LAS float*)(lds + PR_PA); LAS float* PG = (LAS float*)(lds + PR_PG);
    LAS unsigned char* LW = lds + PR_LW; LAS unsigned char* LA = lds + PR_LA; LAS unsigned char* LG = lds + PR_LG;
    LAS float* GM = (LAS float*)(lds + PR_GM); LAS float* TM = (LAS float*)(lds + PR_TM); LAS float* PP = (LAS float*)(lds + PR_PP); LAS float* QQ = (LAS float*)(lds + PR_QQ);
    const int ttile = wid >> 2, ntile = wid & 3; const int ncol = h * 64 + ntile * 16 + fr;
    const int tt = tid >> 4, q = tid & 15, c0 = h * 64 + 4 * q;
    { const f32x4 mu_r = *(const f32x4*)(w.mu + c0), mu_k = *(const f32x4*)(w.mu + 512 + c0), mu_v = *(const f32x4*)(w.mu + 1024 + c0);
      const f32x4 mu_w = *(const f32x4*)(w.mu + 1536 + 4 * q), mu_a = *(const f32x4*)(w.mu + 1600 + 4 * q), mu_g0 = *(const f32x4*)(w.mu + 1664 + 8 * q), mu_g1 = *(const f32x4*)(w.mu + 1668 + 8 * q);
      f32x4 cr = ub4(ld.c[0]), ck = ub4(ld.c[1]), cv = ub4(ld.c[2]), cw = ub4(ld.c[3]), ca = ub4(ld.c[4]), cg0 = ub4(ld.c[5]), cg1 = ub4(ld.c[6]);
      const f32x4 pr = ub4(ld.p[0]), pk = ub4(ld.p[1]), pv = ub4(ld.p[2]), pw = ub4(ld.p[3]), pa = ub4(ld.p[4]), pg0 = ub4(ld.p[5]), pg1 = ub4(ld.p[6]);
      cr = cr + (pr - cr) * mu_r; ck = ck + (pk - ck) * mu_k; cv = cv + (pv - cv) * mu_v; cw = cw + (pw - cw) * mu_w; ca = ca + (pa - ca) * mu_a; cg0 = cg0 + (pg0 - cg0) * mu_g0; cg1 = cg1 + (pg1 - cg1) * mu_g1;
      *(LAS f32x4*)(XR + tt * PS + 4 * q) = cr; *(LAS f32x4*)(XK + tt * PS + 4 * q) = ck; *(LAS f32x4*)(XV + tt * PS + 4 * q) = cv;
      u32x2 o; o.x = pk2(tanh_fast(cw[0]), tanh_fast(cw[1])); o.y = pk2(tanh_fast(cw[2]), tanh_fast(cw[3])); *(LAS u32x2*)(LW + tt * 144 + 8 * q) = o;
      o.x = pk2(ca[0], ca[1]); o.y = pk2(ca[2], ca[3]); *(LAS u32x2*)(LA + tt * 144 + 8 * q) = o;
      u32x4 o4; o4.x = pk2(sigm(cg0[0]), sigm(cg0[1])); o4.y = pk2(sigm(cg0[2]), sigm(cg0[3])); o4.z = pk2(sigm(cg1[0]), sigm(cg1[1])); o4.w = pk2(sigm(cg1[2]), sigm(cg1[3])); *(LAS u32x4*)(LG + tt * 272 + 16 * q) = o4; }
    __syncthreads();
    if (next_item >= 0) prep_load(ld, next_item, ZB);
    { f32x4 wl = (f32x4){0.f, 0.f, 0.f, 0.f}, al = wl, gl = wl;
#pragma unroll
      for (int ks = 0; ks < 2; ++ks) { const bf16x8 aw = *(const LAS bf16x8*)(LW + (ttile * 16 + fr) * 144 + 64 * ks + 16 * fq), aa = *(const LAS bf16x8*)(LA + (ttile * 16 + fr) * 144 + 64 * ks + 16 * fq);
          const bf16x8 bw = *(const bf16x8*)(WlT + (size_t)ncol * 64 + 32 * ks + 8 * fq), ba = *(const bf16x8*)(AlT + (size_t)ncol * 64 + 32 * ks + 8 * fq);
          wl = __builtin_amdgcn_mfma_f32_16x16x32_bf16(aw, bw, wl, 0, 0, 0); al = __builtin_amdgcn_mfma_f32_16x16x32_bf16(aa, ba, al, 0, 0, 0); }
#pragma unroll
      for (int ks = 0; ks < 4; ++ks) { const bf16x8 ag = *(const LAS bf16x8*)(LG + (ttile * 16 + fr) * 272 + 64 * ks + 16 * fq); const bf16x8 bg = *(const bf16x8*)(GlT + (size_t)ncol * 128 + 32 * ks + 8 * fq);
          gl = __builtin_amdgcn_mfma_f32_16x16x32_bf16(ag, bg, gl, 0, 0, 0); }
#pragma unroll
      for (int e = 0; e < 4; ++e) { const int tr = ttile * 16 + 4 * fq + e, nc = ntile * 16 + fr; PW[tr * PS + nc] = wl[e]; PA[tr * PS + nc] = al[e]; PG[tr * PS + nc] = gl[e]; } }
    __syncthreads();
    { const f32x4 c_w0 = *(const f32x4*)(w.w0 + c0), c_a0 = *(const f32x4*)(w.a0 + c0), c_kk = *(const f32x4*)(w.k_k + c0), c_ka = *(const f32x4*)(w.k_a + c0), c_rk = *(const f32x4*)(w.r_k + c0);
      const f32x4 wl = *(LAS f32x4*)(PW + tt * PS + 4 * q), al = *(LAS f32x4*)(PA + tt * PS + 4 * q), gl = *(LAS f32x4*)(PG + tt * PS + 4 * q);
      const f32x4 r4 = *(LAS f32x4*)(XR + tt * PS + 4 * q), k4 = *(LAS f32x4*)(XK + tt * PS + 4 * q), v4 = *(LAS f32x4*)(XV + tt * PS + 4 * q);
      f32x4 dec, a4, kkr, kp; float ssq = 0.f, cs = 0.f;
#pragma unroll
      for (int e = 0; e < 4; ++e) { dec[e] = decay_of(c_w0[e], wl[e]); a4[e] = sigm(c_a0[e] + al[e]); kkr[e] = k4[e] * c_kk[e]; ssq += kkr[e] * kkr[e]; kp[e] = k4[e] * (1.f + (a4[e] - 1.f) * c_ka[e]); cs += r4[e] * kp[e] * c_rk[e]; }
      ssq = red16(ssq); cs = red16(cs); const float inv = 1.f / fmaxf(sqrtf(ssq), 1e-12f);
      const f32x4 kk = kkr * inv;
      *(LAS f32x4*)(PW + tt * PS + 4 * q) = dec; *(LAS f32x4*)(PA + tt * PS + 4 * q) = -kk; *(LAS f32x4*)(PG + tt * PS + 4 * q) = kk * a4; *(LAS f32x4*)(XK + tt * PS + 4 * q) = kp;
      const size_t off = ((size_t)b * T_ + t0 + tt) * 512 + c0; *(f32x4*)(G + off) = gl; *(f32x4*)(BON + off) = v4 * cs; }
    __syncthreads();
    unsigned char* rec0 = REC + (size_t)(bh * 128 + c32 * 2) * RC_BYTES;
    { const int s1 = wid >> 2, arr = wid & 3, k = lane; float Dc = 1.f; LAS float* dst = arr == 0 ? PA : (arr == 1 ? PG : (arr == 2 ? XK : XR));
      float wv[16], xv[16];
#pragma unroll
      for (int t = 0; t < 16; ++t) { const int o = (s1 * 16 + t) * PS + k; wv[t] = PW[o]; xv[t] = dst[o]; }
#pragma unroll
      for (int t = 0; t < 16; ++t) { const int o = (s1 * 16 + t) * PS + k; const float Dp = Dc; Dc *= wv[t];
          float f; if (arr == 0) f = Dp; else if (arr == 3) f = Dc; else f = __builtin_amdgcn_rcpf(Dc);
          dst[o] = xv[t] * f; }
      if (arr == 0) *(float*)(rec0 + (size_t)s1 * RC_BYTES + RC_DC + 4 * k) = Dc; }
    __syncthreads();
    const int s = wid >> 2;
    unsigned char* rec = rec0 + (size_t)s * RC_BYTES;
    { const int which = wid & 3; const LAS float* X = (which < 2) ? PA : XR; const LAS float* Yv = (which & 1) ? XK : PG;
      f32x4 acc = (f32x4){0.f, 0.f, 0.f, 0.f};
#pragma unroll
      for (int m = 0; m < 4; ++m) { const f32x4 xa = *(const LAS f32x4*)(X + (s * 16 + fr) * PS + 16 * m + 4 * fq), yb = *(const LAS f32x4*)(Yv + (s * 16 + fr) * PS + 16 * m + 4 * fq);
#pragma unroll
          for (int j = 0; j < 4; ++j) acc = __builtin_amdgcn_mfma_f32_16x16x4f32(xa[j], yb[j], acc, 0, 0, 0); }
#pragma unroll
      for (int e = 0; e < 4; ++e) { const int t = 4 * fq + e; const bool keep = (which < 2) ? (fr < t) : (fr <= t); GM[((s * 4 + which) * 16 + t) * 20 + fr] = keep ? acc[e] : 0.f; } }
    __syncthreads();
    if (tid >= 256) { const int u = tid - 256; const int ss = u >> 7, k = (u >> 1) & 63, half = u & 1; const LAS float* src = half ? XK : PG; unsigned char* rr = rec0 + (size_t)ss * RC_BYTES + RC_BK + k * 64;
#pragma unroll
        for (int c = 0; c < 2; ++c) { u32x4 o; const LAS float* p = src + (ss * 16 + 8 * c) * PS + k;
            o.x = pk2(p[0], p[PS]); o.y = pk2(p[2 * PS], p[3 * PS]); o.z = pk2(p[4 * PS], p[5 * PS]); o.w = pk2(p[6 * PS], p[7 * PS]);
            *(u32x4*)(rr + (((half * 2 + c) ^ ((k >> 2) & 3)) << 4)) = o; } }
    else if (tid >= 128) { const int ss = (tid - 128) >> 6, v = tid & 63; unsigned char* rr = rec0 + (size_t)ss * RC_BYTES + RC_VT + v * 32;
#pragma unroll
        for (int c = 0; c < 2; ++c) { u32x4 o; const LAS float* p = XV + (ss * 16 + 8 * c) * PS + v;
            o.x = pk2(p[0], p[PS]); o.y = pk2(p[2 * PS], p[3 * PS]); o.z = pk2(p[4 * PS], p[5 * PS]); o.w = pk2(p[6 * PS], p[7 * PS]);
            *(u32x4*)(rr + c * 16) = o; } }
    if (wid == 0 && lane < 32) { const int ss = lane >> 4, j = lane & 15; float x[16];
#pragma unroll
        for (int t = 0; t < 16; ++t) { float sum = (t == j) ? 1.f : 0.f; const LAS float* Lr = GM + ((ss * 4 + 0) * 16 + t) * 20;
#pragma unroll
            for (int i = 0; i < t; ++i) sum += Lr[i] * x[i];
            x[t] = sum; TM[(ss * 16 + t) * 20 + j] = sum;
            if ((t & 3) == 3) asm volatile("" ::: "memory"); } }
    __syncthreads();
    { const f32x4 ta = *(const LAS f32x4*)(TM + (s * 16 + fr) * 20 + 4 * fq); f32x4 acc = (f32x4){0.f, 0.f, 0.f, 0.f};
#pragma unroll
      for (int j = 0; j < 4; ++j) acc = __builtin_amdgcn_mfma_f32_16x16x4f32(ta[j], PA[(s * 16 + 4 * fq + j) * PS + ntile * 16 + fr], acc, 0, 0, 0);
#pragma unroll
      for (int e = 0; e < 4; ++e) { const int t = 4 * fq + e, k = ntile * 16 + fr; PP[(s * 16 + t) * PS + k] = acc[e];
          *(bf16_t*)(rec + RC_P + t * 128 + ((((k >> 3) ^ ((t >> 1) & 7))) << 4) + (k & 7) * 2) = (bf16_t)f2bf(acc[e]); }
      if (ntile == 0) { f32x4 aq = (f32x4){0.f, 0.f, 0.f, 0.f};
#pragma unroll
          for (int j = 0; j < 4; ++j) aq = __builtin_amdgcn_mfma_f32_16x16x4f32(ta[j], GM[((s * 4 + 1) * 16 + 4 * fq + j) * 20 + fr], aq, 0, 0, 0);
#pragma unroll
          for (int e = 0; e < 4; ++e) { const int t = 4 * fq + e; QQ[(s * 16 + t) * 20 + fr] = aq[e];
              *(bf16_t*)(rec + RC_Q + t * 64 + ((((fr >> 3)) ^ ((t >> 2) & 3)) << 4) + (fr & 7) * 2) = (bf16_t)f2bf(aq[e]);
              *(bf16_t*)(rec + RC_Q + t * 64 + (((2 + (fr >> 3)) ^ ((t >> 2) & 3)) << 4) + (fr & 7) * 2) = (bf16_t)0; } } }
    __syncthreads();
    { const f32x4 ma = *(const LAS f32x4*)(GM + ((s * 4 + 2) * 16 + fr) * 20 + 4 * fq); f32x4 acc;
#pragma unroll
      for (int e = 0; e < 4; ++e) acc[e] = XR[(s * 16 + 4 * fq + e) * PS + ntile * 16 + fr];
#pragma unroll
      for (int j = 0; j < 4; ++j) acc = __builtin_amdgcn_mfma_f32_16x16x4f32(ma[j], PP[(s * 16 + 4 * fq + j) * PS + ntile * 16 + fr], acc, 0, 0, 0);
#pragma unroll
      for (int e = 0; e < 4; ++e) { const int t = 4 * fq + e, k = ntile * 16 + fr; *(bf16_t*)(rec + RC_P2 + t * 128 + ((((k >> 3) ^ ((t >> 1) & 7))) << 4) + (k & 7) * 2) = (bf16_t)f2bf(acc[e]); }
      if (ntile == 0) { f32x4 aq;
#pragma unroll
          for (int e = 0; e < 4; ++e) aq[e] = GM[((s * 4 + 3) * 16 + 4 * fq + e) * 20 + fr];
#pragma unroll
          for (int j = 0; j < 4; ++j) aq = __builtin_amdgcn_mfma_f32_16x16x4f32(ma[j], QQ[(s * 16 + 4 * fq + j) * 20 + fr], aq, 0, 0, 0);
#pragma unroll
          for (int e = 0; e < 4; ++e) { const int t = 4 * fq + e;
              *(bf16_t*)(rec + RC_Q2 + t * 64 + ((((fr >> 3)) ^ ((t >> 2) & 3)) << 4) + (fr & 7) * 2) = (bf16_t)f2bf(aq[e]);
              *(bf16_t*)(rec + RC_Q2 + t * 64 + (((2 + (fr >> 3)) ^ ((t >> 2) & 3)) << 4) + (fr & 7) * 2) = (bf16_t)0; } } }
    __syncthreads();
}

struct Ops { bf16x8 P0, P1, P20, P21, Q, Q2, VT, BK0, BK1, BK2, BK3; f32x4 DC0, DC1, DC2, DC3; };
__device__ __forceinline__ void load_ops(Ops& o, const unsigned char* rec, int fr, int fq, int v0) {
    const int sw8 = (fr >> 1) & 7, sw4 = (fr >> 2) & 3;
    o.P0 = *(const bf16x8*)(rec + RC_P + fr * 128 + ((fq ^ sw8) << 4)); o.P1 = *(const bf16x8*)(rec + RC_P + fr * 128 + (((4 + fq) ^ sw8) << 4));
    o.P20 = *(const bf16x8*)(rec + RC_P2 + fr * 128 + ((fq ^ sw8) << 4)); o.P21 = *(const bf16x8*)(rec + RC_P2 + fr * 128 + (((4 + fq) ^ sw8) << 4));
    o.Q = *(const bf16x8*)(rec + RC_Q + fr * 64 + ((fq ^ sw4) << 4)); o.Q2 = *(const bf16x8*)(rec + RC_Q2 + fr * 64 + ((fq ^ sw4) << 4));
    o.VT = *(const bf16x8*)(rec + RC_VT + (v0 + fr) * 32 + (fq & 1) * 16);
    o.BK0 = *(const bf16x8*)(rec + RC_BK + (fr) * 64 + ((fq ^ sw4) << 4)); o.BK1 = *(const bf16x8*)(rec + RC_BK + (16 + fr) * 64 + ((fq ^ sw4) << 4));
    o.BK2 = *(const bf16x8*)(rec + RC_BK + (32 + fr) * 64 + ((fq ^ sw4) << 4)); o.BK3 = *(const bf16x8*)(rec + RC_BK + (48 + fr) * 64 + ((fq ^ sw4) << 4));
    o.DC0 = *(const f32x4*)(rec + RC_DC + (4 * fq) * 4); o.DC1 = *(const f32x4*)(rec + RC_DC + (16 + 4 * fq) * 4); o.DC2 = *(const f32x4*)(rec + RC_DC + (32 + 4 * fq) * 4); o.DC3 = *(const f32x4*)(rec + RC_DC + (48 + 4 * fq) * 4);
}
__device__ __forceinline__ void hilo_store(LAS unsigned char* Shi, LAS unsigned char* Slo, int fr, int fq, int mt, f32x4 sv) {
    u32x2 hi, lo; hi.x = pk2(sv[0], sv[1]); hi.y = pk2(sv[2], sv[3]);
    const float r0 = sv[0] - __builtin_bit_cast(float, hi.x << 16), r1 = sv[1] - __builtin_bit_cast(float, hi.x & 0xffff0000u), r2 = sv[2] - __builtin_bit_cast(float, hi.y << 16), r3 = sv[3] - __builtin_bit_cast(float, hi.y & 0xffff0000u);
    lo.x = pk2(r0, r1); lo.y = pk2(r2, r3);
    *(LAS u32x2*)(Shi + fr * 144 + (16 * mt + 4 * fq) * 2) = hi; *(LAS u32x2*)(Slo + fr * 144 + (16 * mt + 4 * fq) * 2) = lo;
}
__device__ __forceinline__ void seq_step(const Ops& o, f32x4 (&st)[4], LAS unsigned char* Shi, LAS unsigned char* Slo, LAS unsigned char* Ul, int fr, int fq, float* yrow) {
    hilo_store(Shi, Slo, fr, fq, 0, st[0]); hilo_store(Shi, Slo, fr, fq, 1, st[1]); hilo_store(Shi, Slo, fr, fq, 2, st[2]); hilo_store(Shi, Slo, fr, fq, 3, st[3]);
    asm volatile("s_waitcnt lgkmcnt(0)" ::: "memory");
    const bf16x8 sh0 = *(const LAS bf16x8*)(Shi + fr * 144 + 16 * fq), sh1 = *(const LAS bf16x8*)(Shi + fr * 144 + 64 + 16 * fq), sl0 = *(const LAS bf16x8*)(Slo + fr * 144 + 16 * fq), sl1 = *(const LAS bf16x8*)(Slo + fr * 144 + 64 + 16 * fq);
    const bf16x8 zero8 = (bf16x8){0, 0, 0, 0, 0, 0, 0, 0}; const bf16x8 vq = (fq < 2) ? o.VT : zero8;
    f32x4 ut = (f32x4){0.f, 0.f, 0.f, 0.f}, yt = ut;
    ut = __builtin_amdgcn_mfma_f32_16x16x32_bf16(o.P0, sh0, ut, 0, 0, 0); yt = __builtin_amdgcn_mfma_f32_16x16x32_bf16(o.P20, sh0, yt, 0, 0, 0);
    ut = __builtin_amdgcn_mfma_f32_16x16x32_bf16(o.P1, sh1, ut, 0, 0, 0); yt = __builtin_amdgcn_mfma_f32_16x16x32_bf16(o.P21, sh1, yt, 0, 0, 0);
    ut = __builtin_amdgcn_mfma_f32_16x16x32_bf16(o.P0, sl0, ut, 0, 0, 0); yt = __builtin_amdgcn_mfma_f32_16x16x32_bf16(o.P20, sl0, yt, 0, 0, 0);
    ut = __builtin_amdgcn_mfma_f32_16x16x32_bf16(o.P1, sl1, ut, 0, 0, 0); yt = __builtin_amdgcn_mfma_f32_16x16x32_bf16(o.P21, sl1, yt, 0, 0, 0);
    ut = __builtin_amdgcn_mfma_f32_16x16x32_bf16(o.Q, vq, ut, 0, 0, 0); yt = __builtin_amdgcn_mfma_f32_16x16x32_bf16(o.Q2, vq, yt, 0, 0, 0);
    { u32x2 uu; uu.x = pk2(ut[0], ut[1]); uu.y = pk2(ut[2], ut[3]); *(LAS u32x2*)(Ul + fr * 48 + 8 * fq) = uu; }
#pragma unroll
    for (int e = 0; e < 4; ++e) yrow[(size_t)(4 * fq + e) * 512] = yt[e];
    asm volatile("s_waitcnt lgkmcnt(0)" ::: "memory");
    const bf16x8 uf = *(const LAS bf16x8*)(Ul + fr * 48 + 16 * (fq & 1)); const bf16x8 uv = (fq < 2) ? uf : o.VT;
    st[0] = __builtin_amdgcn_mfma_f32_16x16x32_bf16(o.BK0, uv, st[0], 0, 0, 0); st[1] = __builtin_amdgcn_mfma_f32_16x16x32_bf16(o.BK1, uv, st[1], 0, 0, 0);
    st[2] = __builtin_amdgcn_mfma_f32_16x16x32_bf16(o.BK2, uv, st[2], 0, 0, 0); st[3] = __builtin_amdgcn_mfma_f32_16x16x32_bf16(o.BK3, uv, st[3], 0, 0, 0);
    st[0] = st[0] * o.DC0; st[1] = st[1] * o.DC1; st[2] = st[2] * o.DC2; st[3] = st[3] * o.DC3;
}
__device__ __forceinline__ void seq_unit(LAS unsigned char* lds, int bh, int wv, const unsigned char* REC, float* Y, float* out) {
    const int lane = threadIdx.x & 63, fr = lane & 15, fq = lane >> 4, v0 = wv * 16, b = bh >> 3, h = bh & 7;
    LAS unsigned char* Shi = lds + wv * 5376; LAS unsigned char* Slo = Shi + 2304; LAS unsigned char* Ul = Slo + 2304;
    f32x4 st[4];
#pragma unroll
    for (int i = 0; i < 4; ++i) st[i] = (f32x4){0.f, 0.f, 0.f, 0.f};
    const unsigned char* rec = REC + (size_t)bh * 128 * RC_BYTES;
    float* ybase = Y + (size_t)b * T_ * 512 + h * 64 + v0 + fr;
    Ops A, B; load_ops(A, rec, fr, fq, v0);
    for (int c = 0; c < 128; c += 2) {
        load_ops(B, rec + (size_t)(c + 1) * RC_BYTES, fr, fq, v0);
        seq_step(A, st, Shi, Slo, Ul, fr, fq, ybase + (size_t)(c * 16) * 512);
        if (c + 2 < 128) load_ops(A, rec + (size_t)(c + 2) * RC_BYTES, fr, fq, v0);
        seq_step(B, st, Shi, Slo, Ul, fr, fq, ybase + (size_t)((c + 1) * 16) * 512);
    }
#pragma unroll
    for (int mt = 0; mt < 4; ++mt) *(f32x4*)(out + O_WKVP + ((size_t)(b * 8 + h) * 64 + v0 + fr) * 64 + 16 * mt + 4 * fq) = st[mt];
}

struct Args { const float* in[28]; float* out; unsigned char* ws; int ph_lo, ph_hi; };
constexpr int N_PH = 10;

__global__ void __launch_bounds__(512, 2) fwd_kernel(Args args) {
    extern __shared__ __attribute__((aligned(16))) unsigned char lds_raw[];
    LAS unsigned char* lds = (LAS unsigned char*)lds_raw;
    const int tid = threadIdx.x, lane = tid & 63, wid = __builtin_amdgcn_readfirstlane(tid >> 6);
    const int G = gridDim.x, bx = blockIdx.x;
    const int gw = bx * 8 + wid, NGW = G * 8;
    unsigned char* ws = args.ws; float* out = args.out;
    const float* x = args.in[0]; const float* xs = args.in[1];
    unsigned* ctl = (unsigned*)(ws + WS_CTL);
    float* SS1 = (float*)(ws + CTL_SS1); float* SS1S = (float*)(ws + CTL_SS1S); float* SS2 = (float*)(ws + CTL_SS2); float* SS2S = (float*)(ws + CTL_SS2S);
    bf16_t* WinT = (bf16_t*)(ws + WS_WIN); bf16_t* WaT = (bf16_t*)(ws + WS_WA); bf16_t* WbT = (bf16_t*)(ws + WS_WB); bf16_t* WoT = (bf16_t*)(ws + WS_WO); bf16_t* WupT = (bf16_t*)(ws + WS_WUP); bf16_t* WdnT = (bf16_t*)(ws + WS_WDN);
    bf16_t* WlT = (bf16_t*)(ws + WS_WL); bf16_t* AlT = (bf16_t*)(ws + WS_AL); bf16_t* GlT = (bf16_t*)(ws + WS_GL);
    unsigned char* sm = ws + WS_SMALL;
    bf16_t* H1S = (bf16_t*)(sm + SM_H1S); float* ZS = (float*)(sm + SM_ZS); bf16_t* ATTS = (bf16_t*)(sm + SM_ATTS); bf16_t* RWS = (bf16_t*)(sm + SM_RWS); bf16_t* MGS = (bf16_t*)(sm + SM_MGS); bf16_t* X1GS = (bf16_t*)(sm + SM_X1GS); bf16_t* US = (bf16_t*)(sm + SM_US);
    bf16_t* H1 = (bf16_t*)(ws + WS_H1); bf16_t* QKV = (bf16_t*)(ws + WS_QKV); bf16_t* ZB = (bf16_t*)(ws + WS_ZB); bf16_t* U = (bf16_t*)(ws + WS_U); bf16_t* GATE = (bf16_t*)(ws + WS_GATE);
    bf16_t* OG = (bf16_t*)(ws + WS_OG); float* LSE = (float*)(ws + WS_LSE); bf16_t* ATT = (bf16_t*)(ws + WS_ATT); bf16_t* RW = (bf16_t*)(ws + WS_RW); bf16_t* MG = (bf16_t*)(ws + WS_MG);
    float* Yb = (float*)(ws + WS_Y); float* Gb = (float*)(ws + WS_G); float* BON = (float*)(ws + WS_BON); float* TMP = (float*)(ws + WS_TMP);
    SP sp; sp.ZS = ZS; sp.b_gate = args.in[9]; sp.out = out; sp.xs = xs; sp.g2 = args.in[24]; sp.MGS = MGS; sp.X1GS = X1GS; sp.US = US; sp.SS1S = SS1S; sp.SS2S = SS2S;
    const int lo = args.ph_lo, hi = args.ph_hi;
    if (tid < 32) ((volatile LAS unsigned*)(lds + MISC_OFF))[tid] = 0u;
    __syncthreads();
    if (lo < 0) cg::this_grid().sync();
    XcdBarrier xbar = xcd_barrier_post((unsigned*)(ws + CTL_BAR), (volatile LAS unsigned*)(lds + MISC_OFF) + 8);
#ifndef MK_ONLY
#define MK_ONLY -1
#endif
#define IN(k) ((MK_ONLY < 0 || MK_ONLY == (k)) && lo <= (k) && (k) < hi)
#define SEAM(k) do { if (IN(k) && IN((k) + 1)) { xcd_barrier(xbar); } } while (0)

    if (IN(0)) {
        LAS float* scr = (LAS float*)(lds + wid * 16384);
        constexpr int I_IN = 16 * 192, I_A = 4 * 32, I_B = 8 * 32, I_O = 16 * 32, I_UP = 16 * 128, I_DN = 64 * 32, I_WL = 16, I_AL = 16, I_GL = 32;
        constexpr int NITEMS = I_IN + I_A + I_B + I_O + I_UP + I_DN + I_WL + I_AL + I_GL;
        for (int it = gw; it < NITEMS; it += NGW) {
            int r = it;
            if (r < I_IN) { p0_transpose_item(args.in[8], 1024, 6144, WinT, scr, r, lane); continue; } r -= I_IN;
            if (r < I_A) { p0_transpose_item(args.in[21], 256, 1024, WaT, scr, r, lane); continue; } r -= I_A;
            if (r < I_B) { p0_transpose_item(args.in[22], 512, 1024, WbT, scr, r, lane); continue; } r -= I_B;
            if (r < I_O) { p0_transpose_item(args.in[23], 1024, 1024, WoT, scr, r, lane); continue; } r -= I_O;
            if (r < I_UP) { p0_transpose_item(args.in[25], 1024, 4096, WupT, scr, r, lane); continue; } r -= I_UP;
            if (r < I_DN) { p0_transpose_item(args.in[26], 4096, 1024, WdnT, scr, r, lane); continue; } r -= I_DN;
            if (r < I_WL) { p0_transpose_item(args.in[12], 64, 512, WlT, scr, r, lane); continue; } r -= I_WL;
            if (r < I_AL) { p0_transpose_item(args.in[14], 64, 512, AlT, scr, r, lane); continue; } r -= I_AL;
            p0_transpose_item(args.in[15], 128, 512, GlT, scr, r, lane);
        }
        for (int m = gw; m < M_ + MS_; m += NGW) { if (m < M_) rms_row_to_bf16(x + (size_t)m * D_, args.in[7], H1 + (size_t)m * D_, lane); else rms_row_to_bf16(xs + (size_t)(m - M_) * D_, args.in[7], H1S + (size_t)(m - M_) * D_, lane); }
        __syncthreads();
    }
    SEAM(0);
    if (IN(1)) {
        pg8::Gemm g{H1, WinT, M_, NIN_, D_}; pg8::StaticOrder S; S.init(M_, NIN_, G, bx);
        EpiZ E{QKV, ZB, GATE, args.in[9], out};
        pg8::gemm_phase<EpiZ, pg8::StaticOrder, true, true>(lds, g, S, E);
        sample_gemm<0>(lds, H1S, D_, WinT, nullptr, 0, nullptr, NIN_, sp);
    }
    SEAM(1);
    RwW w; w.mu = args.in[10]; w.w0 = args.in[11]; w.wl = args.in[12]; w.a0 = args.in[13]; w.al = args.in[14]; w.gl = args.in[15]; w.k_k = args.in[16]; w.k_a = args.in[17]; w.r_k = args.in[18]; w.gn_g = args.in[19]; w.gn_b = args.in[20];
    unsigned char* REC = ws + WS_REC;
    if (IN(2)) {
        for (int rep = 0; rep < PROBE_PREP; ++rep)
        { PrepLd ld; prep_load(ld, bx, ZB);
          for (int it = bx; it < 4096; it += G) prep_item(lds, it, (it + G < 4096) ? it + G : -1, ld, ZB, w, WlT, AlT, GlT, Gb, BON, REC); }
    }
    SEAM(2);
    if (IN(3)) {
        for (int rep = 0; rep < PROBE_SEQ; ++rep)
        if (bx < 64 && wid < 4) seq_unit(lds, bx, wid, REC, Yb, out);
        __syncthreads();
        volatile LAS int* qslot = (volatile LAS int*)(lds + MISC_OFF);
        constexpr int NQ = 32 + 256 + 1536;
        for (;;) {
            if (tid == 0) *qslot = (int)atomicAdd(ctl, 1u);
            __syncthreads(); int item = *qslot; __syncthreads();
            if (item >= NQ * PROBE_ATTN) break;
            item = item % NQ;
            if (item < 32) sample_attn(lds, item, ZS, args.in[2], args.in[3], args.in[4], ATTS);
            else if (item < 288) sample_rwkv(lds, item - 32, ZS, args.in[5], args.in[6], w, out, RWS);
            else attn_unit(lds, item - 288, QKV, OG, LSE);
        }
    }
    SEAM(3);
    if (IN(4)) {
        const float* gn_g = args.in[19]; const float* gn_b = args.in[20];
        for (int m = gw; m < M_; m += NGW) {
            { const int hs = lane >> 4; const float l0 = LSE[(size_t)m * 12 + hs], l1 = LSE[(size_t)m * 12 + 4 + hs], l2 = LSE[(size_t)m * 12 + 8 + hs]; const float mm = fmaxf(l0, fmaxf(l1, l2));
              const float w0 = __expf(l0 - mm), w1 = __expf(l1 - mm), w2 = __expf(l2 - mm); const float inv = 1.f / (w0 + w1 + w2);
              const f32x4 o0 = load4bf(OG + (size_t)m * 768 + 4 * lane), o1 = load4bf(OG + (size_t)m * 768 + 256 + 4 * lane), o2 = load4bf(OG + (size_t)m * 768 + 512 + 4 * lane);
              store4bf(ATT + (size_t)m * 256 + 4 * lane, (o0 * w0 + o1 * w1 + o2 * w2) * inv); }
            { const size_t off = (size_t)m * 512 + 8 * lane; const f32x4 y0 = *(const f32x4*)(Yb + off), y1 = *(const f32x4*)(Yb + off + 4);
              const float mu = red8((y0[0] + y0[1]) + (y0[2] + y0[3]) + (y1[0] + y1[1]) + (y1[2] + y1[3])) * (1.f / 64.f); const f32x4 d0 = y0 - mu, d1 = y1 - mu;
              const float var = red8((d0[0] * d0[0] + d0[1] * d0[1]) + (d0[2] * d0[2] + d0[3] * d0[3]) + (d1[0] * d1[0] + d1[1] * d1[1]) + (d1[2] * d1[2] + d1[3] * d1[3])) * (1.f / 64.f); const float rstd = rsqrtf(var + GN_EPS);
              const f32x4 g0 = *(const f32x4*)(gn_g + 8 * lane), g1 = *(const f32x4*)(gn_g + 8 * lane + 4), b0 = *(const f32x4*)(gn_b + 8 * lane), b1 = *(const f32x4*)(gn_b + 8 * lane + 4);
              const f32x4 bo0 = *(const f32x4*)(BON + off), bo1 = *(const f32x4*)(BON + off + 4), gg0 = *(const f32x4*)(Gb + off), gg1 = *(const f32x4*)(Gb + off + 4);
              store8bf(RW + off, (d0 * rstd * g0 + b0 + bo0) * gg0, (d1 * rstd * g1 + b1 + bo1) * gg1); }
        }
    }
    SEAM(4);
    if (IN(5)) {
        pg8::StaticOrder S; S.init(M_, D_, G, bx);
        int ka = 256, kb = 512; asm volatile("" : "+s"(ka), "+s"(kb));
        { pg8::Gemm g{ATT, WaT, M_, D_, ka}; EpiPA E{GATE, TMP}; pg8::gemm_phase<EpiPA, pg8::StaticOrder, true, true>(lds, g, S, E); }
        { pg8::Gemm g{RW, WbT, M_, D_, kb}; EpiPB E{GATE, TMP, MG}; pg8::gemm_phase<EpiPB, pg8::StaticOrder, true, true>(lds, g, S, E); }
        sample_gemm<1>(lds, ATTS, 256, WaT, RWS, 512, WbT, D_, sp);
    }
    SEAM(5);
    if (IN(6)) {
        pg8::Gemm g{MG, WoT, M_, D_, D_}; pg8::StaticOrder S; S.init(M_, D_, G, bx);
        EpiRes<true> E{x, out + O_Y, H1, args.in[24], SS1};
        pg8::gemm_phase<EpiRes<true>, pg8::StaticOrder, true, true>(lds, g, S, E);
        sample_gemm<2>(lds, MGS, D_, WoT, nullptr, 0, nullptr, D_, sp);
    }
    SEAM(6);
    if (IN(7)) {
        pg8::Gemm g{H1, WupT, M_, FF_, D_}; pg8::StaticOrder S; S.init(M_, FF_, G, bx);
        EpiUp E{SS1, U};
        pg8::gemm_phase<EpiUp, pg8::StaticOrder, true, true>(lds, g, S, E);
        sample_gemm<3>(lds, X1GS, D_, WupT, nullptr, 0, nullptr, FF_, sp);
    }
    SEAM(7);
    if (IN(8)) {
        pg8::Gemm g{U, WdnT, M_, D_, FF_}; pg8::StaticOrder S; S.init(M_, D_, G, bx);
        EpiRes<false> E{out + O_Y, out + O_Y, nullptr, nullptr, SS2};
        pg8::gemm_phase<EpiRes<false>, pg8::StaticOrder, true, true>(lds, g, S, E);
        sample_gemm<4>(lds, US, FF_, WdnT, nullptr, 0, nullptr, D_, sp);
    }
    SEAM(8);
    if (IN(9)) {
        const float* gf = args.in[27];
        for (int m = gw; m < M_ + MS_; m += NGW) {
            float* row = (m < M_) ? (out + O_Y + (size_t)m * D_) : (out + O_YS + (size_t)(m - M_) * D_); const float ss = (m < M_) ? SS2[m] : SS2S[m - M_];
            const float rs = rsqrtf(ss * (1.f / D_) + NORM_EPS);
#pragma unroll
            for (int j = 0; j < 4; ++j) { f32x4* p = (f32x4*)row + lane + 64 * j; const f32x4 gg = *((const f32x4*)gf + lane + 64 * j); *p = *p * rs * gg; }
        }
    }
#undef IN
#undef SEAM
}
}

#ifndef MK_N_LAUNCHES
#define MK_N_LAUNCHES 1
#endif
extern "C" void kernel_launch(void* const* d_in, const int* in_sizes, int n_in, void* d_out, int out_size, void* d_ws, size_t ws_size, hipStream_t stream) {
    static int grid = 0;
    if (grid == 0) {
        if (n_in != 28 || (size_t)out_size != mk::O_END || ws_size < mk::WS_END) { fprintf(stderr, "kernel_launch: unexpected shapes: n_in %d out %d ws %zu\n", n_in, out_size, ws_size); grid = -1; return; }
        int dev = 0, cus = 0, per_cu = 0;
        if (hipGetDevice(&dev) != hipSuccess || hipDeviceGetAttribute(&cus, hipDeviceAttributeMultiprocessorCount, dev) != hipSuccess) { grid = -1; return; }
        if (hipFuncSetAttribute((const void*)mk::fwd_kernel, hipFuncAttributeMaxDynamicSharedMemorySize, mk::LDS_BYTES) != hipSuccess) { fprintf(stderr, "kernel_launch: hipFuncSetAttribute failed\n"); grid = -1; return; }
        if (hipOccupancyMaxActiveBlocksPerMultiprocessor(&per_cu, (const void*)mk::fwd_kernel, 512, mk::LDS_BYTES) != hipSuccess || per_cu < 1) { fprintf(stderr, "kernel_launch: occupancy query says %d\n", per_cu); }
        (void)hipGetLastError();
        grid = cus;
    }
    if (grid < 0) return;
    (void)hipMemsetAsync((char*)d_ws + mk::WS_CTL, 0, mk::CTL_ZERO_BYTES, stream);
    mk::Args a{};
    for (int i = 0; i < 28; ++i) a.in[i] = (const float*)d_in[i];
    a.out = (float*)d_out; a.ws = (unsigned char*)d_ws;
    if (MK_N_LAUNCHES == 1) {
        a.ph_lo = 0; a.ph_hi = mk::N_PH;
        void* params[] = {&a};
        hipError_t e = hipLaunchCooperativeKernel((const void*)mk::fwd_kernel, dim3(grid), dim3(512), params, mk::LDS_BYTES, stream);
        if (e != hipSuccess) fprintf(stderr, "cooperative launch failed: %s (grid %d)\n", hipGetErrorString(e), grid);
    } else {
        for (int ph = 0; ph < mk::N_PH; ++ph) { a.ph_lo = ph; a.ph_hi = ph + 1; hipLaunchKernelGGL(mk::fwd_kernel, dim3(grid), dim3(512), mk::LDS_BYTES, stream, a); }
    }
}
```

Measured before the change: 1.063 ms.

## Re-layout QKV per head/dilation phase, prefetch attention tiles, batch row-wise passes

The QKV epilogue now writes Q/K/V in a per-(sel,batch,head) layout with rows permuted by dilation phase, so attention tiles load contiguously. The attention unit prefetches the next item's K/V/Q into registers while computing the current one, and it swaps the MFMA operands so P stays in registers instead of going through LDS. Other changes: bf16 conversion via the native vector convert, vectorised loads in the sample attention, RMSNorm and finalisation loops that handle 2-4 rows per wave, and a progress counter in the recurrence. The prefetch adds register pressure, and the separate attention queue and progress slot add atomic and LDS coordination.

```diff
diff --git a/kernel.hip b/kernel.hip
--- a/kernel.hip
+++ b/kernel.hip
@@ -189,12 +189,14 @@
 constexpr int RING_BYTES = 131072, MISC_OFF = RING_BYTES + 320, LDS_BYTES = 147456;
 
 __device__ __forceinline__ float bf2f(unsigned short h) { return __builtin_bit_cast(float, (unsigned)h << 16); }
-__device__ __forceinline__ unsigned f2bf(float f) { unsigned u = __builtin_bit_cast(unsigned, f); return (u + 0x7fffu + ((u >> 16) & 1u)) >> 16; }
-__device__ __forceinline__ unsigned pk2(float lo, float hi) { return f2bf(lo) | (f2bf(hi) << 16); }
+__device__ __forceinline__ unsigned pk2(float lo, float hi);
+__device__ __forceinline__ unsigned f2bf(float f) { return pk2(f, 0.f) & 0xffffu; }
+typedef float f32x2_t __attribute__((ext_vector_type(2))); typedef __bf16 bf16x2_t __attribute__((ext_vector_type(2)));
+__device__ __forceinline__ unsigned pk2(float lo, float hi) { const f32x2_t v = {lo, hi}; const bf16x2_t b = __builtin_convertvector(v, bf16x2_t); return __builtin_bit_cast(unsigned, b); }
 __device__ __forceinline__ float sigm(float x) { return __builtin_amdgcn_rcpf(1.f + __expf(-x)); }
 __device__ __forceinline__ float tanh_fast(float x) { return 1.f - 2.f * __builtin_amdgcn_rcpf(1.f + __expf(2.f * x)); }
-__device__ __forceinline__ void store8bf(bf16_t* p, f32x4 v0, f32x4 v1) { u32x4 w; w.x = cvt_pk_bf16(v0[0], v0[1]); w.y = cvt_pk_bf16(v0[2], v0[3]); w.z = cvt_pk_bf16(v1[0], v1[1]); w.w = cvt_pk_bf16(v1[2], v1[3]); *(u32x4*)p = w; }
-__device__ __forceinline__ void store4bf(bf16_t* p, f32x4 v) { u32x2 w; w.x = cvt_pk_bf16(v[0], v[1]); w.y = cvt_pk_bf16(v[2], v[3]); *(u32x2*)p = w; }
+__device__ __forceinline__ void store8bf(bf16_t* p, f32x4 v0, f32x4 v1) { u32x4 w; w.x = pk2(v0[0], v0[1]); w.y = pk2(v0[2], v0[3]); w.z = pk2(v1[0], v1[1]); w.w = pk2(v1[2], v1[3]); *(u32x4*)p = w; }
+__device__ __forceinline__ void store4bf(bf16_t* p, f32x4 v) { u32x2 w; w.x = pk2(v[0], v[1]); w.y = pk2(v[2], v[3]); *(u32x2*)p = w; }
 __device__ __forceinline__ f32x4 load4bf(const bf16_t* p) { const u32x2 w = *(const u32x2*)p; f32x4 r; r[0] = __builtin_bit_cast(float, w.x << 16); r[1] = __builtin_bit_cast(float, w.x & 0xffff0000u); r[2] = __builtin_bit_cast(float, w.y << 16); r[3] = __builtin_bit_cast(float, w.y & 0xffff0000u); return r; }
 template <int CTRL> __device__ __forceinline__ float dppf(float v) { return __builtin_bit_cast(float, __builtin_amdgcn_update_dpp(0, __builtin_bit_cast(int, v), CTRL, 0xF, 0xF, true)); }
 __device__ __forceinline__ float red16(float v) { v += dppf<0xB1>(v); v += dppf<0x4E>(v); v += dppf<0x141>(v); v += dppf<0x140>(v); return v; }
@@ -293,7 +295,9 @@
                     const int col = pn * 256 + bj * 128 + wc * 32 + 8 * fq;
                     const f32x4 v0 = acc[ai][bj][m][0], v1 = acc[ai][bj][m][1];
                     if (pn < 9) {
-                        store8bf(QKV + (size_t)row * QKVW + col, v0, v1);
+                        { const int sel = col / 768, cq = col - sel * 768, hd = cq >> 6, dsh_ = 2 * (hd >> 2);
+                          const int pos = ((t & ((1 << dsh_) - 1)) << (11 - dsh_)) + (t >> dsh_);
+                          store8bf(QKV + ((((size_t)sel * NB_ + b) * 12 + hd) * T_ + pos) * 64 + (cq & 63), v0, v1); }
                         if (col >= 768) {
                             const int kvsel = col >= 1536 ? 1 : 0; const int cc = col - 768 - kvsel * 768; const int head = cc >> 6, g = head >> 2, hs = head & 3, d = cc & 63;
                             const int rows_g = 128 << (2 * g); const int j = t - (T_ - rows_g);
@@ -448,69 +452,96 @@
     for (int j = 0; j < 4; ++j) { const f32x4 gg = *((const f32x4*)g + lane + 64 * j); store4bf(orow + 4 * (lane + 64 * j), v[j] * rs * gg); }
 }
 
+__device__ __forceinline__ void rms_row2_to_bf16(const float* x0, const float* x1, const float* g, bf16_t* o0, bf16_t* o1, int lane) {
+    f32x4 a[4], b[4]; float sa = 0.f, sb = 0.f;
+#pragma unroll
+    for (int j = 0; j < 4; ++j) { a[j] = *((const f32x4*)x0 + lane + 64 * j); b[j] = *((const f32x4*)x1 + lane + 64 * j); }
+#pragma unroll
+    for (int j = 0; j < 4; ++j) { sa += (a[j][0] * a[j][0] + a[j][1] * a[j][1]) + (a[j][2] * a[j][2] + a[j][3] * a[j][3]); sb += (b[j][0] * b[j][0] + b[j][1] * b[j][1]) + (b[j][2] * b[j][2] + b[j][3] * b[j][3]); }
+#pragma unroll
+    for (int o = 1; o < 64; o <<= 1) { sa += __shfl_xor(sa, o); sb += __shfl_xor(sb, o); }
+    const float ra = rsqrtf(sa * (1.f / D_) + NORM_EPS), rb = rsqrtf(sb * (1.f / D_) + NORM_EPS);
+#pragma unroll
+    for (int j = 0; j < 4; ++j) { const f32x4 gg = *((const f32x4*)g + lane + 64 * j); store4bf(o0 + 4 * (lane + 64 * j), a[j] * ra * gg); store4bf(o1 + 4 * (lane + 64 * j), b[j] * rb * gg); }
+}
 constexpr int AT_KS = 0, AT_VT = 36864, AT_PS = 72704;
-__device__ __forceinline__ void attn_unit(LAS unsigned char* lds, int item, const bf16_t* QKV, bf16_t* OG, float* LSE) {
+struct AttnLd { u32x4 k[4], v[4]; bf16x8 q0, q1; };
+__device__ __forceinline__ void attn_load(AttnLd& L, int item, const bf16_t* QKV) {
+    int tid_ = threadIdx.x; asm volatile("" : "+v"(tid_));
+    const int tid = tid_, wid = tid >> 6, lane = tid & 63, fr = lane & 15, fq = lane >> 4;
+    const int blk = item & 15, hs = (item >> 4) & 3, g = (item >> 6) % 3, b = item / 192;
+    const int dsh = 2 * g, nbk = 16 >> dsh, r = blk / nbk, n = blk % nbk, h = g * 4 + hs;
+    const int Lr = T_ >> dsh;
+    const bf16_t* qb = QKV + (((size_t)(0 * NB_ + b) * 12 + h) * T_ + (size_t)r * Lr) * 64;
+    const bf16_t* kb = QKV + (((size_t)(1 * NB_ + b) * 12 + h) * T_ + (size_t)r * Lr) * 64;
+    const bf16_t* vb = QKV + (((size_t)(2 * NB_ + b) * 12 + h) * T_ + (size_t)r * Lr) * 64;
+#pragma unroll
+    for (int i = 0; i < 4; ++i) { const int c = tid + 512 * i, row = c >> 3, part = c & 7; const int e = (n - 1) * 128 + row;
+        L.k[i] = (u32x4){0u, 0u, 0u, 0u}; if (e >= 0) L.k[i] = *(const u32x4*)(kb + (size_t)e * 64 + part * 8); }
+#pragma unroll
+    for (int i = 0; i < 4; ++i) { const int key = tid & 255, part = (tid >> 8) + 2 * i; const int e = (n - 1) * 128 + key;
+        L.v[i] = (u32x4){0u, 0u, 0u, 0u}; if (e >= 0) L.v[i] = *(const u32x4*)(vb + (size_t)e * 64 + part * 8); }
+    const int qi = 16 * wid + fr; const int eq = n * 128 + qi;
+    L.q0 = *(const bf16x8*)(qb + (size_t)eq * 64 + 8 * fq); L.q1 = *(const bf16x8*)(qb + (size_t)eq * 64 + 32 + 8 * fq);
+}
+__device__ __forceinline__ void attn_unit(LAS unsigned char* lds, int item, int next_item, AttnLd& L, const bf16_t* QKV, bf16_t* OG, float* LSE, volatile LAS int* qslot, int tk_pub) {
     int tid_ = threadIdx.x; asm volatile("" : "+v"(tid_));
     const int tid = tid_, wid = __builtin_amdgcn_readfirstlane(tid >> 6), lane = tid & 63, fr = lane & 15, fq = lane >> 4;
     const int blk = item & 15, hs = (item >> 4) & 3, g = (item >> 6) % 3, b = item / 192;
-    const int dsh = 2 * g, dil = 1 << dsh, nbk = 16 >> dsh, r = blk / nbk, n = blk % nbk, h = g * 4 + hs;
+    const int dsh = 2 * g, nbk = 16 >> dsh, r = blk / nbk, n = blk % nbk, h = g * 4 + hs;
     const float slope = exp2f(-8.0f * (float)(h + 1) / 12.0f);
-    const bf16_t* base = QKV + (size_t)b * T_ * QKVW;
-    LAS unsigned char* Ks = lds + AT_KS; LAS unsigned char* Vt = lds + AT_VT; LAS unsigned char* Ps = lds + AT_PS + wid * (16 * 336);
-#pragma unroll
-    for (int i = 0; i < 4; ++i) { const int c = tid + 512 * i, row = c >> 3, part = c & 7; const int e = (n - 1) * 128 + row;
-        u32x4 v = (u32x4){0u, 0u, 0u, 0u}; if (e >= 0) v = *(const u32x4*)(base + (size_t)((e << dsh) + r) * QKVW + 768 + h * 64 + part * 8);
-        *(LAS u32x4*)(Ks + row * 144 + part * 16) = v; }
-#pragma unroll
-    for (int i = 0; i < 4; ++i) { const int key = tid & 255, part = (tid >> 8) + 2 * i; const int e = (n - 1) * 128 + key;
-        u32x4 v = (u32x4){0u, 0u, 0u, 0u}; if (e >= 0) v = *(const u32x4*)(base + (size_t)((e << dsh) + r) * QKVW + 1536 + h * 64 + part * 8);
+    LAS unsigned char* Ks = lds + AT_KS; LAS unsigned char* Vt = lds + AT_VT;
+#pragma unroll
+    for (int i = 0; i < 4; ++i) { const int c = tid + 512 * i, row = c >> 3, part = c & 7; *(LAS u32x4*)(Ks + row * 144 + part * 16) = L.k[i]; }
+#pragma unroll
+    for (int i = 0; i < 4; ++i) { const int key = tid & 255, part = (tid >> 8) + 2 * i; const u32x4 v = L.v[i];
         LAS unsigned short* dst = (LAS unsigned short*)(Vt + (part * 8) * 560 + key * 2);
         dst[0 * 280] = (unsigned short)(v.x & 0xffff); dst[1 * 280] = (unsigned short)(v.x >> 16); dst[2 * 280] = (unsigned short)(v.y & 0xffff); dst[3 * 280] = (unsigned short)(v.y >> 16);
         dst[4 * 280] = (unsigned short)(v.z & 0xffff); dst[5 * 280] = (unsigned short)(v.z >> 16); dst[6 * 280] = (unsigned short)(v.w & 0xffff); dst[7 * 280] = (unsigned short)(v.w >> 16); }
-    for (int idx = tid; idx < 64 * 12; idx += 512) { const int d = idx / 12, k2 = idx % 12; *(LAS unsigned*)(Vt + d * 560 + (256 + 2 * k2) * 2) = 0u; }
-    const int qi = 16 * wid + fr; const int tq = ((n * 128 + qi) << dsh) + r;
-    const bf16x8 qa0 = *(const bf16x8*)(base + (size_t)tq * QKVW + h * 64 + 8 * fq), qa1 = *(const bf16x8*)(base + (size_t)tq * QKVW + h * 64 + 32 + 8 * fq);
-    __syncthreads();
+    if (tid < 64) { const u32x4 z4 = (u32x4){0u, 0u, 0u, 0u}; *(LAS u32x4*)(Vt + tid * 560 + 512) = z4; *(LAS u32x4*)(Vt + tid * 560 + 528) = z4; *(LAS u32x4*)(Vt + tid * 560 + 544) = z4; }
+    const bf16x8 qa0 = L.q0, qa1 = L.q1;
+    __syncthreads();
+    if (next_item >= 0) attn_load(L, next_item, QKV);
     f32x4 s[10];
-    float mx[4] = {-3.0e38f, -3.0e38f, -3.0e38f, -3.0e38f};
+    float mx = -3.0e38f;
+    const int i = 16 * wid + fr;
 #pragma unroll
     for (int jt = 0; jt < 10; ++jt) {
         const int jtile = wid + jt; f32x4 a = (f32x4){0.f, 0.f, 0.f, 0.f};
         if (jtile < 16) {
             const bf16x8 k0 = *(const LAS bf16x8*)(Ks + (jtile * 16 + fr) * 144 + fq * 16), k1 = *(const LAS bf16x8*)(Ks + (jtile * 16 + fr) * 144 + 64 + fq * 16);
-            a = __builtin_amdgcn_mfma_f32_16x16x32_bf16(qa0, k0, a, 0, 0, 0); a = __builtin_amdgcn_mfma_f32_16x16x32_bf16(qa1, k1, a, 0, 0, 0);
+            a = __builtin_amdgcn_mfma_f32_16x16x32_bf16(k0, qa0, a, 0, 0, 0); a = __builtin_amdgcn_mfma_f32_16x16x32_bf16(k1, qa1, a, 0, 0, 0);
         }
-        const int j = jtile * 16 + fr;
-#pragma unroll
-        for (int e = 0; e < 4; ++e) { const int i = 16 * wid + 4 * fq + e; const int delta = 128 + i - j;
+#pragma unroll
+        for (int e = 0; e < 4; ++e) { const int j = jtile * 16 + 4 * fq + e; const int delta = 128 + i - j;
             const bool valid = (jtile < 16) && (delta >= 0) && (delta <= 128) && (n > 0 || j >= 128);
-            const float sc = valid ? (a[e] * 0.125f - slope * (float)(delta << dsh)) : -1.0e30f; a[e] = sc; mx[e] = fmaxf(mx[e], sc); }
+            const float sc = valid ? (a[e] * 0.125f - slope * (float)(delta << dsh)) : -1.0e30f; a[e] = sc; mx = fmaxf(mx, sc); }
         s[jt] = a;
     }
-    float lsum[4];
-#pragma unroll
-    for (int e = 0; e < 4; ++e) { float m = mx[e]; m = fmaxf(m, __shfl_xor(m, 1)); m = fmaxf(m, __shfl_xor(m, 2)); m = fmaxf(m, __shfl_xor(m, 4)); m = fmaxf(m, __shfl_xor(m, 8)); mx[e] = m; lsum[e] = 0.f; }
+    mx = fmaxf(mx, __shfl_xor(mx, 16)); mx = fmaxf(mx, __shfl_xor(mx, 32));
+    float lsum = 0.f;
 #pragma unroll
     for (int jt = 0; jt < 10; ++jt)
 #pragma unroll
-        for (int e = 0; e < 4; ++e) { const float p = __expf(s[jt][e] - mx[e]); lsum[e] += p; *(LAS unsigned short*)(Ps + (4 * fq + e) * 336 + (jt * 16 + fr) * 2) = (unsigned short)f2bf(p); }
-#pragma unroll
-    for (int e = 0; e < 4; ++e) { float l = lsum[e]; l += __shfl_xor(l, 1); l += __shfl_xor(l, 2); l += __shfl_xor(l, 4); l += __shfl_xor(l, 8); lsum[e] = l; }
-    asm volatile("s_waitcnt lgkmcnt(0)" ::: "memory");
+        for (int e = 0; e < 4; ++e) { const float p = __expf(s[jt][e] - mx); lsum += p; s[jt][e] = p; }
+    lsum += __shfl_xor(lsum, 16); lsum += __shfl_xor(lsum, 32);
     f32x4 o[4];
 #pragma unroll
     for (int nt = 0; nt < 4; ++nt) o[nt] = (f32x4){0.f, 0.f, 0.f, 0.f};
 #pragma unroll
-    for (int ks = 0; ks < 5; ++ks) {
-        const bf16x8 pa = *(const LAS bf16x8*)(Ps + fr * 336 + (32 * ks + 8 * fq) * 2);
-#pragma unroll
-        for (int nt = 0; nt < 4; ++nt) { const bf16x8 vb = *(const LAS bf16x8*)(Vt + (nt * 16 + fr) * 560 + (16 * wid + 32 * ks + 8 * fq) * 2); o[nt] = __builtin_amdgcn_mfma_f32_16x16x32_bf16(pa, vb, o[nt], 0, 0, 0); }
-    }
-#pragma unroll
-    for (int e = 0; e < 4; ++e) { const int i = 16 * wid + 4 * fq + e; const int t = ((n * 128 + i) << dsh) + r; const size_t row = (size_t)b * T_ + t; const float inv = 1.f / lsum[e];
-#pragma unroll
-        for (int nt = 0; nt < 4; ++nt) OG[row * 768 + h * 64 + nt * 16 + fr] = (bf16_t)f2bf(o[nt][e] * inv);
-        if (fr == 0) LSE[row * 12 + h] = mx[e] + __logf(lsum[e]); }
+    for (int u = 0; u < 5; ++u) {
+        u32x4 pw; pw.x = pk2(s[2 * u][0], s[2 * u][1]); pw.y = pk2(s[2 * u][2], s[2 * u][3]); pw.z = pk2(s[2 * u + 1][0], s[2 * u + 1][1]); pw.w = pk2(s[2 * u + 1][2], s[2 * u + 1][3]);
+        const bf16x8 pb = __builtin_bit_cast(bf16x8, pw);
+#pragma unroll
+        for (int nt = 0; nt < 4; ++nt) { const LAS unsigned char* vp = Vt + (nt * 16 + fr) * 560 + (16 * wid + 32 * u + 4 * fq) * 2;
+            const u32x2 v0 = *(const LAS u32x2*)vp, v1 = *(const LAS u32x2*)(vp + 32); u32x4 vw; vw.x = v0.x; vw.y = v0.y; vw.z = v1.x; vw.w = v1.y;
+            o[nt] = __builtin_amdgcn_mfma_f32_16x16x32_bf16(__builtin_bit_cast(bf16x8, vw), pb, o[nt], 0, 0, 0); }
+    }
+    { const int t = ((n * 128 + i) << dsh) + r; const size_t row = (size_t)b * T_ + t; const float inv = 1.f / lsum;
+#pragma unroll
+      for (int nt = 0; nt < 4; ++nt) store4bf(OG + row * 768 + h * 64 + nt * 16 + 4 * fq, o[nt] * inv);
+      if (fq == 0) LSE[row * 12 + h] = mx + __logf(lsum); }
+    if (tid == 0) *qslot = tk_pub;
     __syncthreads();
 }
 
@@ -528,21 +559,29 @@
         if (tid < 256) qs[tid] = z[g * 256 + tid];
         __syncthreads();
         { const int hs = tid >> 7, mi = tid & 127, m = mi + 1; const float slope = exp2f(-8.0f * (float)(g * 4 + hs + 1) / 12.0f);
-          const float* kr = cb + (size_t)(Lb - (m << dsh)) * 512 + hs * 64; float d = 0.f;
-#pragma unroll
-          for (int i = 0; i < 16; ++i) { const f32x4 kv = *(const f32x4*)(kr + 4 * i); const f32x4 qv = *(const LAS f32x4*)(qs + hs * 64 + 4 * i); d += (kv[0] * qv[0] + kv[1] * qv[1]) + (kv[2] * qv[2] + kv[3] * qv[3]); }
+          const float* kr = cb + (size_t)(Lb - (m << dsh)) * 512 + hs * 64; float d = 0.f; f32x4 kv[16];
+#pragma unroll
+          for (int i = 0; i < 16; ++i) kv[i] = *(const f32x4*)(kr + 4 * i);
+#pragma unroll
+          for (int i = 0; i < 16; ++i) { const f32x4 qv = *(const LAS f32x4*)(qs + hs * 64 + 4 * i); d += (kv[i][0] * qv[0] + kv[i][1] * qv[1]) + (kv[i][2] * qv[2] + kv[i][3] * qv[3]); }
           sc[hs * 132 + m] = d * 0.125f - slope * (float)(m << dsh);
-          if (mi == 0) { const float* kn = z + 768 + (g * 4 + hs) * 64; float d0 = 0.f; for (int i = 0; i < 64; ++i) d0 += kn[i] * qs[hs * 64 + i]; sc[hs * 132] = d0 * 0.125f; } }
+          if (mi == 0) { const float* kn = z + 768 + (g * 4 + hs) * 64; float d0 = 0.f;
+#pragma unroll
+              for (int i = 0; i < 16; ++i) { const f32x4 kq = *(const f32x4*)(kn + 4 * i); const f32x4 qv = *(const LAS f32x4*)(qs + hs * 64 + 4 * i); d0 += (kq[0] * qv[0] + kq[1] * qv[1]) + (kq[2] * qv[2] + kq[3] * qv[3]); }
+              sc[hs * 132] = d0 * 0.125f; } }
         __syncthreads();
         if (wid < 4) { const int hs = wid; float v0 = sc[hs * 132 + lane], v1 = sc[hs * 132 + 64 + lane], v2 = lane == 0 ? sc[hs * 132 + 128] : -3.0e38f;
             const float mxx = wave_max(fmaxf(fmaxf(v0, v1), v2)); const float p0 = __expf(v0 - mxx), p1 = __expf(v1 - mxx), p2 = lane == 0 ? __expf(v2 - mxx) : 0.f;
             const float l = wave_sum(p0 + p1 + p2); sc[hs * 132 + lane] = p0; sc[hs * 132 + 64 + lane] = p1; if (lane == 0) { sc[hs * 132 + 128] = p2; ls[g * 4 + hs] = mxx + __logf(l); lsm[hs] = l; } }
         __syncthreads();
-        { const int hs = tid >> 7, d = (tid >> 1) & 63, half = tid & 1; float acc = 0.f;
-          const int m0 = half ? 65 : 0, m1 = half ? 129 : 65;
-          for (int m = m0; m < m1; ++m) { const float vv = (m == 0) ? z[1536 + (g * 4 + hs) * 64 + d] : cb[(size_t)(Lb - (m << dsh)) * 512 + 256 + hs * 64 + d]; acc += sc[hs * 132 + m] * vv; }
-          acc += __shfl_xor(acc, 1);
-          if (half == 0) og[(g * 4 + hs) * 64 + d] = acc / lsm[hs]; }
+        { const int hs = tid >> 7, d4 = (tid >> 3) & 15, mp = tid & 7; f32x4 vv[17];
+#pragma unroll
+          for (int i = 0; i < 17; ++i) { const int m = mp * 17 + i; const float* vp = (m == 0) ? (z + 1536 + (g * 4 + hs) * 64 + 4 * d4) : (cb + (size_t)(Lb - ((m < 129 ? m : 128) << dsh)) * 512 + 256 + hs * 64 + 4 * d4); vv[i] = *(const f32x4*)vp; }
+          f32x4 acc = (f32x4){0.f, 0.f, 0.f, 0.f};
+#pragma unroll
+          for (int i = 0; i < 17; ++i) { const int m = mp * 17 + i; const float p = (m < 129) ? sc[hs * 132 + (m < 129 ? m : 0)] : 0.f; acc = acc + vv[i] * p; }
+          acc[0] = red8(acc[0]); acc[1] = red8(acc[1]); acc[2] = red8(acc[2]); acc[3] = red8(acc[3]);
+          if (mp == 0) { const float inv = 1.f / lsm[hs]; *(LAS f32x4*)(og + (g * 4 + hs) * 64 + 4 * d4) = acc * inv; } }
         __syncthreads();
     }
     if (tid < 256) { const int hs = tid >> 6, d = tid & 63; const float l0 = ls[hs], l1 = ls[4 + hs], l2 = ls[8 + hs]; const float mm = fmaxf(l0, fmaxf(l1, l2));
@@ -565,9 +604,15 @@
         if (tid < 64) xr[tid] = mx; else if (tid < 128) xk[tid - 64] = mx; else if (tid < 192) xv[tid - 128] = mx; else if (tid < 256) lw[tid - 192] = tanhf(mx); else if (tid < 320) la[tid - 256] = mx; else lg[tid - 320] = sigm(mx); }
     __syncthreads();
     if (tid < 192) { const int which = tid >> 6, nn = tid & 63, c = h * 64 + nn; float acc = 0.f;
-        if (which == 0) { for (int j = 0; j < 64; ++j) acc += lw[j] * w.wl[j * 512 + c]; pw[nn] = acc; }
-        else if (which == 1) { for (int j = 0; j < 64; ++j) acc += la[j] * w.al[j * 512 + c]; pa[nn] = acc; }
-        else { for (int j = 0; j < 128; ++j) acc += lg[j] * w.gl[j * 512 + c]; pg[nn] = acc; } }
+        if (which == 0) {
+#pragma unroll 16
+            for (int j = 0; j < 64; ++j) acc += lw[j] * w.wl[j * 512 + c]; pw[nn] = acc; }
+        else if (which == 1) {
+#pragma unroll 16
+            for (int j = 0; j < 64; ++j) acc += la[j] * w.al[j * 512 + c]; pa[nn] = acc; }
+        else {
+#pragma unroll 16
+            for (int j = 0; j < 128; ++j) acc += lg[j] * w.gl[j * 512 + c]; pg[nn] = acc; } }
     __syncthreads();
     if (wid == 0) { const int c = h * 64 + lane; const float r = xr[lane], k = xk[lane], v = xv[lane];
         const float dec = decay_of(w.w0[c], pw[lane]); const float a = sigm(w.a0[c] + pa[lane]);
@@ -757,7 +802,18 @@
     st[2] = __builtin_amdgcn_mfma_f32_16x16x32_bf16(o.BK2, uv, st[2], 0, 0, 0); st[3] = __builtin_amdgcn_mfma_f32_16x16x32_bf16(o.BK3, uv, st[3], 0, 0, 0);
     st[0] = st[0] * o.DC0; st[1] = st[1] * o.DC1; st[2] = st[2] * o.DC2; st[3] = st[3] * o.DC3;
 }
-__device__ __forceinline__ void seq_unit(LAS unsigned char* lds, int bh, int wv, const unsigned char* REC, float* Y, float* out) {
+__device__ __forceinline__ void seq_warm(int bh, int wv, const unsigned char* REC, volatile LAS int* prog) {
+    const int lane = threadIdx.x & 63; const unsigned char* rec = REC + (size_t)bh * 128 * RC_BYTES;
+    for (int c = wv; c < 128; c += 4) {
+        for (int spin = 0; spin < 4096 && *prog + 10 < c; ++spin) __builtin_amdgcn_s_sleep(8);
+        const unsigned char* p = rec + (size_t)c * RC_BYTES + lane * 64; unsigned acc = 0u;
+#pragma unroll
+        for (int i = 0; i < 3; ++i) { const unsigned v = *(const volatile unsigned*)(p + i * 4096); acc += v; }
+        if (lane < 4) { const unsigned v = *(const volatile unsigned*)(p + 3 * 4096); acc += v; }
+        asm volatile("" :: "v"(acc));
+    }
+}
+__device__ __forceinline__ void seq_unit(LAS unsigned char* lds, int bh, int wv, const unsigned char* REC, float* Y, float* out, volatile LAS int* prog) {
     const int lane = threadIdx.x & 63, fr = lane & 15, fq = lane >> 4, v0 = wv * 16, b = bh >> 3, h = bh & 7;
     LAS unsigned char* Shi = lds + wv * 5376; LAS unsigned char* Slo = Shi + 2304; LAS unsigned char* Ul = Slo + 2304;
     f32x4 st[4];
@@ -771,7 +827,9 @@
         seq_step(A, st, Shi, Slo, Ul, fr, fq, ybase + (size_t)(c * 16) * 512);
         if (c + 2 < 128) load_ops(A, rec + (size_t)(c + 2) * RC_BYTES, fr, fq, v0);
         seq_step(B, st, Shi, Slo, Ul, fr, fq, ybase + (size_t)((c + 1) * 16) * 512);
-    }
+        if (wv == 0 && lane == 0) *prog = c + 2;
+    }
+    if (wv == 0 && lane == 0) *prog = 1000;
 #pragma unroll
     for (int mt = 0; mt < 4; ++mt) *(f32x4*)(out + O_WKVP + ((size_t)(b * 8 + h) * 64 + v0 + fr) * 64 + 16 * mt + 4 * fq) = st[mt];
 }
@@ -824,7 +882,10 @@
             if (r < I_AL) { p0_transpose_item(args.in[14], 64, 512, AlT, scr, r, lane); continue; } r -= I_AL;
             p0_transpose_item(args.in[15], 128, 512, GlT, scr, r, lane);
         }
-        for (int m = gw; m < M_ + MS_; m += NGW) { if (m < M_) rms_row_to_bf16(x + (size_t)m * D_, args.in[7], H1 + (size_t)m * D_, lane); else rms_row_to_bf16(xs + (size_t)(m - M_) * D_, args.in[7], H1S + (size_t)(m - M_) * D_, lane); }
+        for (int m0 = gw * 2; m0 < M_ + MS_; m0 += NGW * 2) {
+            const float* xr0 = (m0 < M_) ? (x + (size_t)m0 * D_) : (xs + (size_t)(m0 - M_) * D_); const float* xr1 = (m0 + 1 < M_) ? (x + (size_t)(m0 + 1) * D_) : (xs + (size_t)(m0 + 1 - M_) * D_);
+            bf16_t* o0 = (m0 < M_) ? (H1 + (size_t)m0 * D_) : (H1S + (size_t)(m0 - M_) * D_); bf16_t* o1 = (m0 + 1 < M_) ? (H1 + (size_t)(m0 + 1) * D_) : (H1S + (size_t)(m0 + 1 - M_) * D_);
+            rms_row2_to_bf16(xr0, xr1, args.in[7], o0, o1, lane); }
         __syncthreads();
     }
     SEAM(0);
@@ -845,34 +906,51 @@
     SEAM(2);
     if (IN(3)) {
         for (int rep = 0; rep < PROBE_SEQ; ++rep)
-        if (bx < 64 && wid < 4) seq_unit(lds, bx, wid, REC, Yb, out);
+        { volatile LAS int* prog = (volatile LAS int*)(lds + MISC_OFF) + 4;
+          if (tid == 0) *prog = 0;
+          __syncthreads();
+          if (bx < 64 && wid < 4) seq_unit(lds, bx, wid, REC, Yb, out, prog); }
         __syncthreads();
         volatile LAS int* qslot = (volatile LAS int*)(lds + MISC_OFF);
-        constexpr int NQ = 32 + 256 + 1536;
         for (;;) {
             if (tid == 0) *qslot = (int)atomicAdd(ctl, 1u);
-            __syncthreads(); int item = *qslot; __syncthreads();
-            if (item >= NQ * PROBE_ATTN) break;
-            item = item % NQ;
-            if (item < 32) sample_attn(lds, item, ZS, args.in[2], args.in[3], args.in[4], ATTS);
-            else if (item < 288) sample_rwkv(lds, item - 32, ZS, args.in[5], args.in[6], w, out, RWS);
-            else attn_unit(lds, item - 288, QKV, OG, LSE);
+            __syncthreads(); const int item = *qslot; __syncthreads();
+            if (item >= 288 * PROBE_ATTN) break;
+            if ((item % 288) < 32) sample_attn(lds, item % 288, ZS, args.in[2], args.in[3], args.in[4], ATTS);
+            else sample_rwkv(lds, (item % 288) - 32, ZS, args.in[5], args.in[6], w, out, RWS);
+        }
+        {
+            constexpr int NA = 1536 * PROBE_ATTN;
+            if (tid == 0) { qslot[0] = (int)atomicAdd(ctl + 1, 1u); qslot[1] = (int)atomicAdd(ctl + 1, 1u); }
+            __syncthreads(); int cur = qslot[0], nxt = qslot[1]; __syncthreads();
+            AttnLd L;
+            if (cur < NA) attn_load(L, cur % 1536, QKV);
+            while (cur < NA) {
+                int tk = 0; if (tid == 0) tk = (int)atomicAdd(ctl + 1, 1u);
+                attn_unit(lds, cur % 1536, (nxt < NA) ? (nxt % 1536) : -1, L, QKV, OG, LSE, qslot, tk);
+                const int nn = *qslot;
+                cur = nxt; nxt = nn;
+            }
         }
     }
     SEAM(3);
     if (IN(4)) {
         const float* gn_g = args.in[19]; const float* gn_b = args.in[20];
-        for (int m = gw; m < M_; m += NGW) {
-            { const int hs = lane >> 4; const float l0 = LSE[(size_t)m * 12 + hs], l1 = LSE[(size_t)m * 12 + 4 + hs], l2 = LSE[(size_t)m * 12 + 8 + hs]; const float mm = fmaxf(l0, fmaxf(l1, l2));
-              const float w0 = __expf(l0 - mm), w1 = __expf(l1 - mm), w2 = __expf(l2 - mm); const float inv = 1.f / (w0 + w1 + w2);
-              const f32x4 o0 = load4bf(OG + (size_t)m * 768 + 4 * lane), o1 = load4bf(OG + (size_t)m * 768 + 256 + 4 * lane), o2 = load4bf(OG + (size_t)m * 768 + 512 + 4 * lane);
-              store4bf(ATT + (size_t)m * 256 + 4 * lane, (o0 * w0 + o1 * w1 + o2 * w2) * inv); }
-            { const size_t off = (size_t)m * 512 + 8 * lane; const f32x4 y0 = *(const f32x4*)(Yb + off), y1 = *(const f32x4*)(Yb + off + 4);
-              const float mu = red8((y0[0] + y0[1]) + (y0[2] + y0[3]) + (y1[0] + y1[1]) + (y1[2] + y1[3])) * (1.f / 64.f); const f32x4 d0 = y0 - mu, d1 = y1 - mu;
-              const float var = red8((d0[0] * d0[0] + d0[1] * d0[1]) + (d0[2] * d0[2] + d0[3] * d0[3]) + (d1[0] * d1[0] + d1[1] * d1[1]) + (d1[2] * d1[2] + d1[3] * d1[3])) * (1.f / 64.f); const float rstd = rsqrtf(var + GN_EPS);
-              const f32x4 g0 = *(const f32x4*)(gn_g + 8 * lane), g1 = *(const f32x4*)(gn_g + 8 * lane + 4), b0 = *(const f32x4*)(gn_b + 8 * lane), b1 = *(const f32x4*)(gn_b + 8 * lane + 4);
-              const f32x4 bo0 = *(const f32x4*)(BON + off), bo1 = *(const f32x4*)(BON + off + 4), gg0 = *(const f32x4*)(Gb + off), gg1 = *(const f32x4*)(Gb + off + 4);
-              store8bf(RW + off, (d0 * rstd * g0 + b0 + bo0) * gg0, (d1 * rstd * g1 + b1 + bo1) * gg1); }
+        for (int m0 = gw * 2; m0 < M_; m0 += NGW * 2) {
+            f32x4 o0[2], o1[2], o2[2], y0[2], y1[2], bo0[2], bo1[2], gg0[2], gg1[2]; float l0[2], l1[2], l2[2];
+            const int hs = lane >> 4;
+#pragma unroll
+            for (int u = 0; u < 2; ++u) { const size_t m = (size_t)(m0 + u); l0[u] = LSE[m * 12 + hs]; l1[u] = LSE[m * 12 + 4 + hs]; l2[u] = LSE[m * 12 + 8 + hs];
+                o0[u] = load4bf(OG + m * 768 + 4 * lane); o1[u] = load4bf(OG + m * 768 + 256 + 4 * lane); o2[u] = load4bf(OG + m * 768 + 512 + 4 * lane);
+                const size_t off = m * 512 + 8 * lane; y0[u] = *(const f32x4*)(Yb + off); y1[u] = *(const f32x4*)(Yb + off + 4); bo0[u] = *(const f32x4*)(BON + off); bo1[u] = *(const f32x4*)(BON + off + 4); gg0[u] = *(const f32x4*)(Gb + off); gg1[u] = *(const f32x4*)(Gb + off + 4); }
+            const f32x4 g0 = *(const f32x4*)(gn_g + 8 * lane), g1 = *(const f32x4*)(gn_g + 8 * lane + 4), b0 = *(const f32x4*)(gn_b + 8 * lane), b1 = *(const f32x4*)(gn_b + 8 * lane + 4);
+#pragma unroll
+            for (int u = 0; u < 2; ++u) { const size_t m = (size_t)(m0 + u);
+                const float mm = fmaxf(l0[u], fmaxf(l1[u], l2[u])); const float w0 = __expf(l0[u] - mm), w1 = __expf(l1[u] - mm), w2 = __expf(l2[u] - mm); const float inv = 1.f / (w0 + w1 + w2);
+                store4bf(ATT + m * 256 + 4 * lane, (o0[u] * w0 + o1[u] * w1 + o2[u] * w2) * inv);
+                const float mu = red8((y0[u][0] + y0[u][1]) + (y0[u][2] + y0[u][3]) + (y1[u][0] + y1[u][1]) + (y1[u][2] + y1[u][3])) * (1.f / 64.f); const f32x4 d0 = y0[u] - mu, d1 = y1[u] - mu;
+                const float var = red8((d0[0] * d0[0] + d0[1] * d0[1]) + (d0[2] * d0[2] + d0[3] * d0[3]) + (d1[0] * d1[0] + d1[1] * d1[1]) + (d1[2] * d1[2] + d1[3] * d1[3])) * (1.f / 64.f); const float rstd = rsqrtf(var + GN_EPS);
+                store8bf(RW + m * 512 + 8 * lane, (d0 * rstd * g0 + b0 + bo0[u]) * gg0[u], (d1 * rstd * g1 + b1 + bo1[u]) * gg1[u]); }
         }
     }
     SEAM(4);
@@ -907,11 +985,18 @@
     SEAM(8);
     if (IN(9)) {
         const float* gf = args.in[27];
-        for (int m = gw; m < M_ + MS_; m += NGW) {
-            float* row = (m < M_) ? (out + O_Y + (size_t)m * D_) : (out + O_YS + (size_t)(m - M_) * D_); const float ss = (m < M_) ? SS2[m] : SS2S[m - M_];
-            const float rs = rsqrtf(ss * (1.f / D_) + NORM_EPS);
-#pragma unroll
-            for (int j = 0; j < 4; ++j) { f32x4* p = (f32x4*)row + lane + 64 * j; const f32x4 gg = *((const f32x4*)gf + lane + 64 * j); *p = *p * rs * gg; }
+        for (int m0 = gw * 4; m0 < M_ + MS_; m0 += NGW * 4) {
+            float* rowp[4]; float rs[4]; f32x4 v[4][4];
+#pragma unroll
+            for (int u = 0; u < 4; ++u) { const int m = m0 + u; rowp[u] = (m < M_) ? (out + O_Y + (size_t)m * D_) : (out + O_YS + (size_t)(m - M_) * D_); const float ss = (m < M_) ? SS2[m] : SS2S[m - M_]; rs[u] = rsqrtf(ss * (1.f / D_) + NORM_EPS); }
+#pragma unroll
+            for (int u = 0; u < 4; ++u)
+#pragma unroll
+                for (int j = 0; j < 4; ++j) v[u][j] = *((const f32x4*)rowp[u] + lane + 64 * j);
+#pragma unroll
+            for (int j = 0; j < 4; ++j) { const f32x4 gg = *((const f32x4*)gf + lane + 64 * j);
+#pragma unroll
+                for (int u = 0; u < 4; ++u) *((f32x4*)rowp[u] + lane + 64 * j) = v[u][j] * rs[u] * gg; }
         }
     }
 #undef IN
```

After: 1.043 ms. Within noise of the previous version (-1.9%).
